# Performance work log

Measured on AMD Instinct MI355X. Metric: run time of the kernel, lower is better.

Reference implementation:

```python
"""Hybrid decoder trunk: DEPTH layers of a parallel-head-group token mixer, memory cross-attention and a convolutional gated MLP.

Each layer (pre-RMSNorm residual sub-layers):
  1. parallel head-group mixer: ONE combined input projection D_MODEL -> IN_WIDTH whose columns are partitioned into
     [pool channels | attn q | attn k | attn v | RG-LRU x-branch | RG-LRU gate branch];
     mixer A (multi-scale causal pooling, 4 channel groups, windows 2/4/8/16),
     mixer B (causal dilated sliding-window attention, (128,1),(512,4),(2048,16), QK-norm + ALiBi,
              patterns merged by their softmax denominators),
     mixer C (Griffin recurrent branch: width-4 causal depthwise conv -> RG-LRU, times GeLU gate branch);
     outputs concatenated over head groups (256 + 384 + 384 = D_MODEL) -> ONE output projection.
  2. cross-attention (4 heads, QK-norm, no positional bias) into 256 memory tokens.
  3. gated MLP with width-3 causal depthwise conv between up-projection and GeLU.

Inputs: x (BATCH, SEQ, D_MODEL) f32, mem (BATCH, 256, D_MODEL) f32, per-layer parameters stacked along a leading DEPTH axis.
Output: (BATCH, SEQ, D_MODEL).
"""
import jax, jax.numpy as jnp
from jax import lax

D_MODEL = 1024
BATCH = 32
SEQ = 2048
DEPTH = 4

MEM_LEN = 256
POOL_WIDTH = D_MODEL // 4
POOL_GROUPS = 4
POOL_WINDOWS = (2, 4, 8, 16)
HEAD_DIM = 64
ATTN_WIDTH = 3 * D_MODEL // 8
ATTN_HEADS = ATTN_WIDTH // HEAD_DIM
DILATED_PATTERNS = ((128, 1), (512, 4), (2048, 16))
ATTN_BLOCK = 128
LRU_WIDTH = 3 * D_MODEL // 8
LRU_BLOCKS = 6
LRU_CONV = 4
LRU_C = 8.0
MIX_WIDTH = POOL_WIDTH + ATTN_WIDTH + LRU_WIDTH
IN_WIDTH = POOL_WIDTH + 3 * ATTN_WIDTH + 2 * LRU_WIDTH
MEM_HEADS = 4
MEM_HEAD_DIM = D_MODEL // MEM_HEADS
D_FF = 2816
FFN_CONV = 3
EPS = 1e-6


def rmsnorm(x, g):
    xf = x.astype(jnp.float32)
    xf = xf * lax.rsqrt(jnp.mean(xf * xf, axis=-1, keepdims=True) + EPS)
    return (xf * g.astype(jnp.float32)).astype(x.dtype)


def causal_dwconv(x, w, b):
    K = w.shape[0]
    S = x.shape[1]
    xp = jnp.pad(x, ((0, 0), (K - 1, 0), (0, 0)))
    out = b
    for k in range(K):
        out = out + w[k] * xp[:, K - 1 - k:K - 1 - k + S]
    return out


def alibi_slopes(n):
    return jnp.asarray([2.0 ** (-8.0 * (h + 1) / n) for h in range(n)], dtype=jnp.float32)


def pool_mixer(u, pool_w, pool_scale):
    B, S, _ = u.shape
    gw = POOL_WIDTH // POOL_GROUPS
    uf = u.astype(jnp.float32)
    csum = jnp.cumsum(uf, axis=1)
    cp = jnp.concatenate([jnp.zeros_like(csum[:, :1]), csum], axis=1)
    outs = []
    for g, w in enumerate(POOL_WINDOWS):
        sl = slice(g * gw, (g + 1) * gw)
        end = cp[:, 1:, sl]
        start = jnp.concatenate([jnp.zeros((B, w - 1, gw), jnp.float32), cp[:, :S - w + 1, sl]], axis=1)
        count = jnp.minimum(jnp.arange(1, S + 1), w).astype(jnp.float32)[None, :, None]
        outs.append((end - start) / count - uf[:, :, sl])
    pooled = jnp.stack(outs, axis=2)
    mixed = jnp.einsum('bsgc,gcd->bsgd', pooled, pool_w.astype(jnp.float32)).reshape(B, S, POOL_WIDTH)
    return (mixed * pool_scale.astype(jnp.float32)).astype(u.dtype)


def sliding_window_attn(q, k, v, slopes_step, window):
    N, L, H, hd = q.shape
    Q = ATTN_BLOCK
    nb = -(-L // Q)
    Lp = nb * Q
    pad = ((0, 0), (0, Lp - L), (0, 0), (0, 0))
    q, k, v = jnp.pad(q, pad), jnp.pad(k, pad), jnp.pad(v, pad)
    qb = q.reshape(N, nb, Q, H, hd)

    def with_prev(t):
        cur = t.reshape(N, nb, Q, H, hd)
        prev = jnp.concatenate([jnp.zeros_like(cur[:, :1]), cur[:, :-1]], axis=1)
        return jnp.concatenate([prev, cur], axis=2)

    kb, vb = with_prev(k), with_prev(v)
    s = jnp.einsum('nbqhd,nbkhd->nbhqk', qb, kb) * (hd ** -0.5)
    dist = Q + jnp.arange(Q)[:, None] - jnp.arange(2 * Q)[None, :]
    key_pos = jnp.arange(nb)[:, None] * Q - Q + jnp.arange(2 * Q)[None, :]
    valid = ((dist >= 0) & (dist <= window))[None, :, :] & (key_pos >= 0)[:, None, :]
    s = s - slopes_step[:, None, None] * dist.astype(jnp.float32)
    s = jnp.where(valid[None, :, None], s, -jnp.inf)
    m = jnp.max(s, axis=-1, keepdims=True)
    p = jnp.exp(s - m)
    den = jnp.sum(p, axis=-1, keepdims=True)
    o = jnp.einsum('nbhqk,nbkhd->nbqhd', p, vb) / jnp.transpose(den, (0, 1, 3, 2, 4))
    lse = jnp.transpose((m + jnp.log(den))[..., 0], (0, 1, 3, 2))
    return o.reshape(N, Lp, H, hd)[:, :L], lse.reshape(N, Lp, H)[:, :L]


def dilated_attention(q, k, v, slopes):
    B, S, H, hd = q.shape
    outs, lses = [], []
    for window, d in DILATED_PATTERNS:
        L = S // d

        def to_sub(t):
            return t.reshape(B, L, d, H, hd).transpose(0, 2, 1, 3, 4).reshape(B * d, L, H, hd)

        o, lse = sliding_window_attn(to_sub(q), to_sub(k), to_sub(v), slopes * d, window // d)
        outs.append(o.reshape(B, d, L, H, hd).transpose(0, 2, 1, 3, 4).reshape(B, S, H, hd))
        lses.append(lse.reshape(B, d, L, H).transpose(0, 2, 1, 3).reshape(B, S, H))
    wts = jax.nn.softmax(jnp.stack(lses, axis=0), axis=0)
    return jnp.sum(wts[..., None] * jnp.stack(outs, axis=0), axis=0)


def rg_lru(x, w_a, b_a, w_x, b_x, lam):
    B, S, C = x.shape
    xb = x.reshape(B, S, LRU_BLOCKS, C // LRU_BLOCKS)
    r = jax.nn.sigmoid(jnp.einsum('bsgc,gcd->bsgd', xb, w_a.astype(jnp.float32)).reshape(B, S, C) + b_a.astype(jnp.float32))
    i = jax.nn.sigmoid(jnp.einsum('bsgc,gcd->bsgd', xb, w_x.astype(jnp.float32)).reshape(B, S, C) + b_x.astype(jnp.float32))
    log_a = -LRU_C * r * jax.nn.softplus(-lam.astype(jnp.float32))
    a = jnp.exp(log_a)
    bterm = jnp.sqrt(-jnp.expm1(2.0 * log_a)) * (i * x)

    def combine(c1, c2):
        a1, b1 = c1
        a2, b2 = c2
        return a1 * a2, a2 * b1 + b2

    _, h = lax.associative_scan(combine, (a, bterm), axis=1)
    return h


def mixer_block(h, w_in, pool_w, pool_scale, q_gain, k_gain, lru_conv_w, lru_conv_b,
                lru_wa, lru_ba, lru_wx, lru_bx, lru_lambda, w_out, slopes):
    B, S, _ = h.shape
    P, A, R = POOL_WIDTH, ATTN_WIDTH, LRU_WIDTH
    proj = jnp.einsum('bsd,de->bse', h, w_in)
    u_pool, q, k, v, x_lru, y_lru = jnp.split(proj, [P, P + A, P + 2 * A, P + 3 * A, P + 3 * A + R], axis=-1)
    out_pool = pool_mixer(u_pool, pool_w, pool_scale)
    qh = rmsnorm(q.reshape(B, S, ATTN_HEADS, HEAD_DIM), q_gain).astype(jnp.float32)
    kh = rmsnorm(k.reshape(B, S, ATTN_HEADS, HEAD_DIM), k_gain).astype(jnp.float32)
    vh = v.reshape(B, S, ATTN_HEADS, HEAD_DIM).astype(jnp.float32)
    out_attn = dilated_attention(qh, kh, vh, slopes).reshape(B, S, A).astype(h.dtype)
    xc = causal_dwconv(x_lru, lru_conv_w, lru_conv_b).astype(jnp.float32)
    hr = rg_lru(xc, lru_wa, lru_ba, lru_wx, lru_bx, lru_lambda)
    out_lru = (hr * jax.nn.gelu(y_lru.astype(jnp.float32))).astype(h.dtype)
    mixed = jnp.concatenate([out_pool, out_attn, out_lru], axis=-1)
    return jnp.einsum('bse,ed->bsd', mixed, w_out)


def memory_attn(h, mem_n, w_q, w_kv, qg, kg, w_o):
    B, S, _ = h.shape
    M = mem_n.shape[1]
    q = rmsnorm(jnp.einsum('bsd,de->bse', h, w_q).reshape(B, S, MEM_HEADS, MEM_HEAD_DIM), qg)
    k, v = jnp.split(jnp.einsum('bmd,de->bme', mem_n, w_kv), 2, axis=-1)
    k = rmsnorm(k.reshape(B, M, MEM_HEADS, MEM_HEAD_DIM), kg)
    v = v.reshape(B, M, MEM_HEADS, MEM_HEAD_DIM)
    s = jnp.einsum('bshd,bmhd->bhsm', q.astype(jnp.float32), k.astype(jnp.float32)) * (MEM_HEAD_DIM ** -0.5)
    p = jax.nn.softmax(s, axis=-1)
    o = jnp.einsum('bhsm,bmhd->bshd', p, v.astype(jnp.float32)).reshape(B, S, D_MODEL).astype(h.dtype)
    return jnp.einsum('bse,ed->bsd', o, w_o)


def conv_ffn(h, w_up, conv_w, conv_b, w_down):
    g, u = jnp.split(jnp.einsum('bsd,df->bsf', h, w_up), 2, axis=-1)
    g = causal_dwconv(g, conv_w, conv_b)
    return jnp.einsum('bsf,fd->bsd', jax.nn.gelu(g) * u, w_down)


def setup_inputs(seed: int = 0) -> dict:
    key = jax.random.key(seed)
    ks = jax.random.split(key, 32)
    L = DEPTH
    gw = POOL_WIDTH // POOL_GROUPS
    bw = LRU_WIDTH // LRU_BLOCKS

    def nrm(k, shape, scale):
        return jax.random.normal(k, shape, jnp.float32) * scale

    a0 = jax.random.uniform(ks[14], (L, LRU_WIDTH), jnp.float32, 0.9, 0.999)
    return {
        'x': nrm(ks[0], (BATCH, SEQ, D_MODEL), 1.0),
        'mem': nrm(ks[1], (BATCH, MEM_LEN, D_MODEL), 1.0),
        'norm_mix': 1.0 + nrm(ks[2], (L, D_MODEL), 0.1),
        'w_in': nrm(ks[3], (L, D_MODEL, IN_WIDTH), D_MODEL ** -0.5),
        'pool_w': nrm(ks[4], (L, POOL_GROUPS, gw, gw), gw ** -0.5),
        'pool_scale': 1.0 + nrm(ks[5], (L, POOL_WIDTH), 0.1),
        'q_gain': 1.0 + nrm(ks[6], (L, HEAD_DIM), 0.1),
        'k_gain': 1.0 + nrm(ks[7], (L, HEAD_DIM), 0.1),
        'lru_conv_w': nrm(ks[8], (L, LRU_CONV, LRU_WIDTH), LRU_CONV ** -0.5),
        'lru_conv_b': nrm(ks[9], (L, LRU_WIDTH), 0.02),
        'lru_wa': nrm(ks[10], (L, LRU_BLOCKS, bw, bw), bw ** -0.5),
        'lru_ba': nrm(ks[11], (L, LRU_WIDTH), 0.02),
        'lru_wx': nrm(ks[12], (L, LRU_BLOCKS, bw, bw), bw ** -0.5),
        'lru_bx': nrm(ks[13], (L, LRU_WIDTH), 0.02),
        'lru_lambda': jnp.log(a0) - jnp.log1p(-a0),
        'w_out': nrm(ks[15], (L, MIX_WIDTH, D_MODEL), MIX_WIDTH ** -0.5),
        'norm_mem': 1.0 + nrm(ks[16], (L, D_MODEL), 0.1),
        'norm_memkv': 1.0 + nrm(ks[17], (L, D_MODEL), 0.1),
        'w_q_mem': nrm(ks[18], (L, D_MODEL, D_MODEL), D_MODEL ** -0.5),
        'w_kv_mem': nrm(ks[19], (L, D_MODEL, 2 * D_MODEL), D_MODEL ** -0.5),
        'mq_gain': 1.0 + nrm(ks[20], (L, MEM_HEAD_DIM), 0.1),
        'mk_gain': 1.0 + nrm(ks[21], (L, MEM_HEAD_DIM), 0.1),
        'w_o_mem': nrm(ks[22], (L, D_MODEL, D_MODEL), D_MODEL ** -0.5),
        'norm_ffn': 1.0 + nrm(ks[23], (L, D_MODEL), 0.1),
        'w_up': nrm(ks[24], (L, D_MODEL, 2 * D_FF), D_MODEL ** -0.5),
        'ffn_conv_w': nrm(ks[25], (L, FFN_CONV, D_FF), FFN_CONV ** -0.5),
        'ffn_conv_b': nrm(ks[26], (L, D_FF), 0.02),
        'w_down': nrm(ks[27], (L, D_FF, D_MODEL), D_FF ** -0.5),
    }


def reference(x, mem, norm_mix, w_in, pool_w, pool_scale, q_gain, k_gain, lru_conv_w, lru_conv_b,
              lru_wa, lru_ba, lru_wx, lru_bx, lru_lambda, w_out, norm_mem, norm_memkv, w_q_mem,
              w_kv_mem, mq_gain, mk_gain, w_o_mem, norm_ffn, w_up, ffn_conv_w, ffn_conv_b, w_down):
    slopes = alibi_slopes(ATTN_HEADS)
    h = x
    for l in range(DEPTH):
        h = h + mixer_block(rmsnorm(h, norm_mix[l]), w_in[l], pool_w[l], pool_scale[l], q_gain[l], k_gain[l],
                            lru_conv_w[l], lru_conv_b[l], lru_wa[l], lru_ba[l], lru_wx[l], lru_bx[l],
                            lru_lambda[l], w_out[l], slopes)
        h = h + memory_attn(rmsnorm(h, norm_mem[l]), rmsnorm(mem, norm_memkv[l]), w_q_mem[l], w_kv_mem[l],
                            mq_gain[l], mk_gain[l], w_o_mem[l])
        h = h + conv_ffn(rmsnorm(h, norm_ffn[l]), w_up[l], ffn_conv_w[l], ffn_conv_b[l], w_down[l])
    return h
```

## Files before the change

kernel.hip:

```cpp
#include <hip/hip_runtime.h>
#include <hip/hip_cooperative_groups.h>
#include <cstdio>
#include <cstdint>
namespace cg = cooperative_groups;
namespace pg8 {
#define PG8_LAS __attribute__((address_space(3)))
typedef unsigned short bf16_t;
typedef short bf16x8 __attribute__((ext_vector_type(8)));
typedef float f32x4 __attribute__((ext_vector_type(4)));
typedef unsigned u32x4 __attribute__((ext_vector_type(4)));
constexpr int BM = 256, BK = 64, HALF = 128, HTB = HALF * BK * 2  , STAGE_BYTES = 8 * HTB, NXCD = 8, WGM = 8;

__host__ __device__ __forceinline__ int lds_byte(int r, int c) { const int st = (r >> 4) * 2 + (c >> 5), rr = r & 15, cc = c & 31, ob = rr * 64 + cc * 2; return st * 1024 + (ob ^ (((ob >> 9) & 1) << 5)); }
__host__ __device__ __forceinline__ void stage_rc(int b, int& R, int& C) { const int st = b / 1024, sb = b % 1024, swz = sb ^ (((sb >> 9) & 1) << 5); R = (st >> 1) * 16 + swz / 64; C = (st & 1) * 32 + (swz % 64) / 2; }
__host__ __device__ __forceinline__ int perm32(int rho) { const int n = rho >> 4, i = rho & 15; return 8 * (i >> 2) + 4 * n + (i & 3); }

struct Unit { int pm, pn; };
struct Gemm { const bf16_t* A; const bf16_t* Bt; int M, N, K; };

struct StaticOrder {
    int nM, nN, nwg, G, c;
    __host__ __device__ void init(int M, int N, int G_, int c_) { nM = M / BM; nN = N / BM; nwg = nM * nN; G = G_; c = c_; }
    __host__ __device__ bool next(int i, Unit& u) const {
        const long L = (long)i * G + c; if (L >= nwg) return false;
        int wgid = (int)L; { const int q = nwg / NXCD, r = nwg % NXCD, xcd = wgid % NXCD, off = wgid / NXCD; wgid = (xcd < r ? xcd * (q + 1) : r * (q + 1) + (xcd - r) * q) + off; }
        const int nig = WGM * nN, gid = wgid / nig, fm = gid * WGM, gsz = (nM - fm) < WGM ? (nM - fm) : WGM;
        u.pm = fm + ((wgid % nig) % gsz); u.pn = (wgid % nig) / gsz; return true;
    }
    __device__ __forceinline__ void a_ready(const Unit&) const {}
    __device__ __forceinline__ void done(const Unit&) const {}
};

__device__ __forceinline__ unsigned cvt_pk_bf16(float lo, float hi) { unsigned r; asm volatile("v_cvt_pk_bf16_f32 %0, %1, %2" : "=v"(r) : "v"(lo), "v"(hi)); return r; }
typedef float f32x2 __attribute__((ext_vector_type(2)));
template <class Epi, class Sched, bool ALIGN_EPI = false, bool SP2 = false>
__device__ __forceinline__ void gemm_phase(PG8_LAS unsigned char* lds, const Gemm g, const Sched& S, const Epi& E) {
    int tid_ = threadIdx.x; asm volatile("" : "+v"(tid_));
    const int tid = tid_, wid = __builtin_amdgcn_readfirstlane(tid >> 6), lane = tid & 63, wr = wid >> 2, wc = wid & 3, fr = lane & 15, fq = lane >> 4;
    const int K = g.K, nt = K / BK;
    unsigned voffA[2], voffB[2];
#pragma unroll
    for (int i = 0; i < 2; ++i) { int R, C; stage_rc(tid * 16 + i * 8192, R, C); const int Rb = Epi::PERM ? ((R & ~31) + perm32(R & 31)) : R;
        voffA[i] = (unsigned)(R * K + C) * 2u; voffB[i] = (unsigned)(Rb * K + C) * 2u; }
    const size_t kstep = (size_t)(BK * 2);
    const size_t hstep = (size_t)HALF * K * 2;
    const size_t tstep = 2 * hstep;
    const unsigned ldsw = (unsigned)wid * 1024u;
    const int aoff = lds_byte(wr * 64 + fr, fq * 8), boff = lds_byte(wc * 32 + fr, fq * 8);
#define PG8_SA(b, h) (((b) * 2 + (h)) * HTB)
#define PG8_SB(b, h) ((4 + (b) * 2 + (h)) * HTB)
#define PG8_STAGE(bufoff, gbase, voff) do { _Pragma("unroll") for (int _i = 0; _i < 2; ++_i) \
        __builtin_amdgcn_global_load_lds((const unsigned*)((const char*)(gbase) + (voff)[_i]), (PG8_LAS unsigned*)(lds + (bufoff) + ldsw + _i * 8192), 16, 0, 0); } while (0)
#define PG8_LDA(dst, b, h) do { _Pragma("unroll") for (int m = 0; m < 4; ++m) _Pragma("unroll") for (int k = 0; k < 2; ++k) dst[m][k] = *(const PG8_LAS bf16x8*)(lds + PG8_SA(b, h) + aoff + m * 2048 + k * 1024); } while (0)
#define PG8_LDB(dst, b, h) do { _Pragma("unroll") for (int n = 0; n < 2; ++n) _Pragma("unroll") for (int k = 0; k < 2; ++k) dst[n][k] = *(const PG8_LAS bf16x8*)(lds + PG8_SB(b, h) + boff + n * 2048 + k * 1024); } while (0)
#define PG8_MMA(ai, bj, At, Bt) do { __builtin_amdgcn_s_setprio(1); _Pragma("unroll") for (int m = 0; m < 4; ++m) _Pragma("unroll") for (int n = 0; n < 2; ++n) _Pragma("unroll") for (int k = 0; k < 2; ++k) \
        acc[ai][bj][m][n] = __builtin_amdgcn_mfma_f32_16x16x32_bf16(Bt[n][k], At[m][k], acc[ai][bj][m][n], 0, 0, 0); __builtin_amdgcn_s_setprio(0); } while (0)
#define PG8_WAIT_V(n) asm volatile("s_waitcnt vmcnt(" #n ")" ::: "memory")
#define PG8_WAIT_L(n) asm volatile("s_waitcnt lgkmcnt(" #n ")" ::: "memory")
#define PG8_BAR __builtin_amdgcn_s_barrier()
#define PG8_SCHED __builtin_amdgcn_sched_barrier(0)
    Unit cur, nxt; int ui = 0;
    if (!S.next(0, cur)) return;
    f32x4 acc[2][2][4][2];
#pragma unroll
    for (int a = 0; a < 2; ++a)
#pragma unroll
        for (int b = 0; b < 2; ++b)
#pragma unroll
            for (int m = 0; m < 4; ++m)
#pragma unroll
                for (int n = 0; n < 2; ++n) acc[a][b][m][n] = (f32x4){0.f, 0.f, 0.f, 0.f};
    bf16x8 At[4][2], B0[2][2], B1[2][2];
    const char* cA = (const char*)g.A + (size_t)cur.pm * tstep; const char* cB = (const char*)g.Bt + (size_t)cur.pn * tstep;
    S.a_ready(cur);
    if constexpr (SP2) {
        PG8_STAGE(PG8_SB(0, 0), cB, voffB); PG8_STAGE(PG8_SB(0, 1), cB + hstep, voffB); PG8_STAGE(PG8_SA(0, 0), cA, voffA); PG8_STAGE(PG8_SA(0, 1), cA + hstep, voffA);
        if (wr == 1) PG8_BAR;
        PG8_WAIT_V(2); PG8_BAR;
        PG8_STAGE(PG8_SB(1, 0), cB + kstep, voffB); PG8_STAGE(PG8_SA(1, 0), cA + kstep, voffA); PG8_STAGE(PG8_SB(1, 1), cB + hstep + kstep, voffB);
        PG8_WAIT_V(6); PG8_BAR;
    } else {
        PG8_STAGE(PG8_SB(0, 0), cB, voffB); PG8_STAGE(PG8_SA(0, 0), cA, voffA); PG8_STAGE(PG8_SB(0, 1), cB + hstep, voffB); PG8_STAGE(PG8_SA(0, 1), cA + hstep, voffA);
        if (wr == 1) PG8_BAR;
        PG8_WAIT_V(4); PG8_BAR;
        PG8_STAGE(PG8_SB(1, 0), cB + kstep, voffB); PG8_STAGE(PG8_SA(1, 0), cA + kstep, voffA); PG8_STAGE(PG8_SB(1, 1), cB + hstep + kstep, voffB);
        PG8_WAIT_V(6); PG8_BAR;
    }
    for (;;) {
        const bool has_next = S.next(ui + 1, nxt);
        const char* nA = has_next ? (const char*)g.A + (size_t)nxt.pm * tstep : cA; const char* nB = has_next ? (const char*)g.Bt + (size_t)nxt.pn * tstep : cB;
        for (int t = 0; t < nt; t += 2) {
            const bool last = (t == nt - 2);
            const char* a1 = cA + (size_t)(t + 1) * kstep;
            const char* a2 = last ? nA : cA + (size_t)(t + 2) * kstep; const char* b2 = last ? nB : cB + (size_t)(t + 2) * kstep;
            const char* a3 = a2 + kstep; const char* b3 = b2 + kstep;
            if (last && has_next) S.a_ready(nxt);
            if constexpr (SP2) {
            PG8_LDB(B0, 0, 0); PG8_LDB(B1, 0, 1); PG8_SCHED; PG8_LDA(At, 0, 0); PG8_STAGE(PG8_SA(1, 1), a1 + hstep, voffA);
            PG8_WAIT_V(8); PG8_WAIT_L(0); PG8_BAR; PG8_MMA(0, 0, At, B0); PG8_MMA(0, 1, At, B1); PG8_BAR; PG8_SCHED;
            PG8_LDA(At, 0, 1); PG8_STAGE(PG8_SB(0, 0), b2, voffB); PG8_STAGE(PG8_SB(0, 1), b2 + hstep, voffB); PG8_STAGE(PG8_SA(0, 0), a2, voffA);
            PG8_WAIT_V(8); PG8_WAIT_L(0); PG8_BAR; PG8_MMA(1, 0, At, B0); PG8_MMA(1, 1, At, B1); PG8_BAR; PG8_SCHED;
            PG8_LDB(B0, 1, 0); PG8_LDB(B1, 1, 1); PG8_SCHED; PG8_LDA(At, 1, 0); PG8_STAGE(PG8_SA(0, 1), a2 + hstep, voffA);
            PG8_WAIT_V(8); PG8_WAIT_L(0); PG8_BAR; PG8_MMA(0, 0, At, B0); PG8_MMA(0, 1, At, B1); PG8_BAR; PG8_SCHED;
            PG8_LDA(At, 1, 1); PG8_STAGE(PG8_SB(1, 0), b3, voffB); PG8_STAGE(PG8_SB(1, 1), b3 + hstep, voffB); PG8_STAGE(PG8_SA(1, 0), a3, voffA);
            PG8_WAIT_V(8); PG8_WAIT_L(0); PG8_BAR; PG8_MMA(1, 0, At, B0); PG8_MMA(1, 1, At, B1); PG8_BAR; PG8_SCHED;
            } else {
            PG8_LDB(B0, 0, 0); PG8_SCHED; PG8_LDA(At, 0, 0); PG8_STAGE(PG8_SA(1, 1), a1 + hstep, voffA);
            PG8_WAIT_L(8); PG8_BAR; PG8_WAIT_L(0); PG8_MMA(0, 0, At, B0); PG8_BAR; PG8_SCHED;
            PG8_LDB(B1, 0, 1); PG8_STAGE(PG8_SB(0, 0), b2, voffB);
            PG8_BAR; PG8_WAIT_L(0); PG8_MMA(0, 1, At, B1); PG8_BAR;
            PG8_LDA(At, 0, 1); PG8_STAGE(PG8_SA(0, 0), a2, voffA);
            PG8_BAR; PG8_WAIT_L(0); PG8_MMA(1, 0, At, B0); PG8_BAR; PG8_SCHED;
            PG8_STAGE(PG8_SB(0, 1), b2 + hstep, voffB);
            PG8_WAIT_V(6); PG8_BAR; PG8_MMA(1, 1, At, B1); PG8_BAR;
            PG8_LDB(B0, 1, 0); PG8_SCHED; PG8_LDA(At, 1, 0); PG8_STAGE(PG8_SA(0, 1), a2 + hstep, voffA);
            PG8_WAIT_L(8); PG8_BAR; PG8_WAIT_L(0); PG8_MMA(0, 0, At, B0); PG8_BAR; PG8_SCHED;
            PG8_LDB(B1, 1, 1); PG8_STAGE(PG8_SB(1, 0), b3, voffB);
            PG8_BAR; PG8_WAIT_L(0); PG8_MMA(0, 1, At, B1); PG8_BAR;
            PG8_LDA(At, 1, 1); PG8_STAGE(PG8_SA(1, 0), a3, voffA);
            PG8_BAR; PG8_WAIT_L(0); PG8_MMA(1, 0, At, B0); PG8_BAR; PG8_SCHED;
            PG8_STAGE(PG8_SB(1, 1), b3 + hstep, voffB);
            PG8_WAIT_V(6); PG8_BAR; PG8_MMA(1, 1, At, B1); PG8_BAR;
            }
        }
        if constexpr (ALIGN_EPI) { if (wr == 0) PG8_BAR; }
        if constexpr (!Epi::AFTER_DRAIN) { E(acc, cur, wr, wc, fr, fq); S.done(cur); }
        if (!has_next) break;
#pragma unroll
        for (int a = 0; a < 2; ++a)
#pragma unroll
            for (int b = 0; b < 2; ++b)
#pragma unroll
                for (int m = 0; m < 4; ++m)
#pragma unroll
                    for (int n = 0; n < 2; ++n) acc[a][b][m][n] = (f32x4){0.f, 0.f, 0.f, 0.f};
        cur = nxt; cA = nA; cB = nB; ++ui;
        if constexpr (ALIGN_EPI) { if (wr == 1) PG8_BAR; }
    }
    PG8_WAIT_V(0);
    if constexpr (!ALIGN_EPI) { if (wr == 0) PG8_BAR; }
    PG8_BAR;
    if constexpr (Epi::AFTER_DRAIN) { E.fused(acc, cur, wr, wc, fr, fq, lds, wid, lane); S.done(cur); }
#undef PG8_SA
#undef PG8_SB
#undef PG8_STAGE
#undef PG8_LDA
#undef PG8_LDB
#undef PG8_MMA
#undef PG8_WAIT_V
#undef PG8_WAIT_L
#undef PG8_BAR
#undef PG8_SCHED
}
}

using pg8::bf16_t; using pg8::bf16x8; using pg8::f32x4; using pg8::u32x4;
typedef unsigned u32x2 __attribute__((ext_vector_type(2)));
typedef short s16x4 __attribute__((ext_vector_type(4)));
#define LAS __attribute__((address_space(3)))

constexpr int NTHREADS = 512;
constexpr int MTOK = 65536, DM = 1024, SEQ = 2048, NBATCH = 32, DEPTH = 4;
constexpr int NPROJ = 2304;
constexpr int INW = 2176;
constexpr int DFF = 2816, DFF2 = 5632;
constexpr int MEMROWS = 8192;
constexpr int MHALF = 32768;
constexpr float EPSF = 1e-6f;
constexpr float LOG2E = 1.4426950408889634f;
constexpr int LDS_BYTES = 155648;
constexpr int LDS_UNIT_OFF = 155648 - 64;
constexpr int LDS_TBL_OFF = 155648 - 512;

constexpr size_t MiB = 1u << 20;
constexpr size_t WS_CTL = 0;
constexpr size_t WS_ST = 1 * MiB;
constexpr size_t WS_STM = 5 * MiB;
constexpr size_t WS_CS = 5 * MiB + 512 * 1024;
constexpr size_t WS_KST = 6 * MiB;
constexpr size_t WS_QST = 14 * MiB;
constexpr size_t WS_MEMB = 22 * MiB;
constexpr size_t WS_W = 38 * MiB;
constexpr size_t W_LAYER = 27 * MiB;
constexpr size_t W_IN = 0, W_OUT = (size_t)(4.5 * MiB), W_Q = (size_t)(6.5 * MiB), W_O = (size_t)(8.5 * MiB), W_UP = (size_t)(10.5 * MiB), W_DOWN = (size_t)(21.5 * MiB);
constexpr size_t WS_WKV = WS_W + 4 * W_LAYER;
constexpr size_t WS_HB = 162 * MiB;
constexpr size_t WS_KV = 290 * MiB;
constexpr size_t WS_BIG = 418 * MiB;
constexpr size_t WS_PROJ = WS_BIG;
constexpr size_t WS_MIXED = WS_BIG + 288 * MiB;
constexpr size_t WS_QM = WS_MIXED + 128 * MiB;
constexpr size_t WS_GU = WS_BIG;
constexpr size_t WS_ACT = WS_BIG + 352 * MiB;
constexpr size_t WS_END = WS_QM + 128 * MiB;
static_assert(WS_WKV + 16 * MiB <= WS_HB, "ws map");
static_assert(WS_ACT + 176 * MiB <= WS_END, "ws map");

struct Args { const float* in[28]; float* out; unsigned char* ws; };
struct Ctx { LAS const unsigned long long* tbl; float* out; unsigned char* ws; };
__device__ __forceinline__ const float* inptr(const Ctx& c, int i) {
    const unsigned long long v = c.tbl[i];
    const unsigned lo = __builtin_amdgcn_readfirstlane((unsigned)v), hi = __builtin_amdgcn_readfirstlane((unsigned)(v >> 32));
    return (const float*)(((unsigned long long)hi << 32) | lo);
}

__device__ __forceinline__ float bf2f(unsigned short b) { return __uint_as_float(((unsigned)b) << 16); }
__device__ __forceinline__ float bflo(unsigned w) { return __uint_as_float(w << 16); }
__device__ __forceinline__ float bfhi(unsigned w) { return __uint_as_float(w & 0xffff0000u); }
__device__ __forceinline__ unsigned pkbf(float lo, float hi) { unsigned r; asm("v_cvt_pk_bf16_f32 %0, %1, %2" : "=v"(r) : "v"(lo), "v"(hi)); return r; }
__device__ __forceinline__ unsigned short f2bf(float f) { return (unsigned short)(pkbf(f, 0.f) & 0xffffu); }
__device__ __forceinline__ float wave_sum(float v) {
#pragma unroll
    for (int o = 1; o < 64; o <<= 1) v += __shfl_xor(v, o);
    return v;
}
__device__ __forceinline__ float sigmoidf_(float x) { return 1.0f / (1.0f + __expf(-x)); }
__device__ __forceinline__ float gelu_tanh(float x) {
    const float u = 0.7978845608028654f * (x + 0.044715f * x * x * x);
    return x / (1.0f + __expf(-2.0f * u));
}
__device__ __forceinline__ int tid_l() { int t = threadIdx.x; asm volatile("" : "+v"(t)); return t; }
__device__ __forceinline__ s16x4 vtr(LAS const unsigned char* p) {
    typedef short v4i16_t __attribute__((ext_vector_type(4)));
    return __builtin_bit_cast(s16x4, __builtin_amdgcn_ds_read_tr16_b64_v4i16((LAS v4i16_t*)p));
}

template <bool QKN> struct EpiBf {
    static constexpr bool PERM = true, AFTER_DRAIN = false;
    bf16_t* O; int ldc; const float* st; float* pst; int npg; const float* cs; const float* qg; const float* kg;
    __device__ __forceinline__ void operator()(const f32x4 (&acc)[2][2][4][2], const pg8::Unit& u, int wr, int wc, int fr, int fq) const {
        int kind = 0; const float* gsel = nullptr;
        if (QKN) { const int c0 = u.pn * 256 + 64 * wc; if (c0 >= 256 && c0 < 640) { kind = 1; gsel = qg; } else if (c0 >= 640 && c0 < 1024) { kind = 2; gsel = kg; } }
#pragma unroll
        for (int ai = 0; ai < 2; ++ai)
#pragma unroll
            for (int m = 0; m < 4; ++m) {
                const int r = u.pm * 256 + ai * 128 + wr * 64 + m * 16 + fr;
                const f32x4* sp = (const f32x4*)(st + (size_t)r * 16);
                const f32x4 s0 = sp[0], s1 = sp[1], s2 = sp[2], s3 = sp[3];
                const float ssum = ((s0[0] + s0[1]) + (s0[2] + s0[3])) + ((s1[0] + s1[1]) + (s1[2] + s1[3])) + ((s2[0] + s2[1]) + (s2[2] + s2[3])) + ((s3[0] + s3[1]) + (s3[2] + s3[3]));
                const float rs = rsqrtf(ssum * (1.0f / 1024.0f) + EPSF);
                f32x4 v[2][2];
#pragma unroll
                for (int bj = 0; bj < 2; ++bj)
#pragma unroll
                    for (int n = 0; n < 2; ++n) v[bj][n] = acc[ai][bj][m][n] * rs;
                if (QKN) {
                    if (kind != 0) {
                        float ss = 0.f;
#pragma unroll
                        for (int bj = 0; bj < 2; ++bj)
#pragma unroll
                            for (int n = 0; n < 2; ++n) ss += (v[bj][n][0] * v[bj][n][0] + v[bj][n][1] * v[bj][n][1]) + (v[bj][n][2] * v[bj][n][2] + v[bj][n][3] * v[bj][n][3]);
                        ss += __shfl_xor(ss, 16); ss += __shfl_xor(ss, 32);
                        float rn = rsqrtf(ss * (1.0f / 64.0f) + EPSF);
                        if (kind == 1) rn *= 0.125f * LOG2E;
#pragma unroll
                        for (int bj = 0; bj < 2; ++bj)
#pragma unroll
                            for (int n = 0; n < 2; ++n) { const f32x4 gv = *(const f32x4*)(gsel + 32 * bj + 8 * fq + 4 * n); v[bj][n] = v[bj][n] * rn * gv; }
                    }
                } else {
                    if (pst) {
#pragma unroll
                        for (int bj = 0; bj < 2; ++bj) {
                            float ss = (v[bj][0][0] * v[bj][0][0] + v[bj][0][1] * v[bj][0][1]) + (v[bj][0][2] * v[bj][0][2] + v[bj][0][3] * v[bj][0][3])
                                     + (v[bj][1][0] * v[bj][1][0] + v[bj][1][1] * v[bj][1][1]) + (v[bj][1][2] * v[bj][1][2] + v[bj][1][3] * v[bj][1][3]);
                            ss += __shfl_xor(ss, 16); ss += __shfl_xor(ss, 32);
                            if (fq == 0) pst[(size_t)r * npg + (u.pn * 8 + bj * 4 + wc)] = ss;
                        }
                    }
                    if (cs) {
#pragma unroll
                        for (int bj = 0; bj < 2; ++bj)
#pragma unroll
                            for (int n = 0; n < 2; ++n) { const f32x4 cv = *(const f32x4*)(cs + u.pn * 256 + bj * 128 + wc * 32 + 8 * fq + 4 * n); v[bj][n] = v[bj][n] * cv; }
                    }
                }
#pragma unroll
                for (int bj = 0; bj < 2; ++bj) {
                    const int col = QKN ? (u.pn * 256 + 64 * wc + 32 * bj + 8 * fq) : (u.pn * 256 + 128 * bj + 32 * wc + 8 * fq);
                    u32x4 w; w.x = pkbf(v[bj][0][0], v[bj][0][1]); w.y = pkbf(v[bj][0][2], v[bj][0][3]); w.z = pkbf(v[bj][1][0], v[bj][1][1]); w.w = pkbf(v[bj][1][2], v[bj][1][3]);
                    *(u32x4*)(O + (size_t)r * ldc + col) = w;
                }
                asm volatile("" ::: "memory");
            }
    }
};

struct EpiRes {
    static constexpr bool PERM = false, AFTER_DRAIN = false;
    const float* resid; float* out; bf16_t* hb; float* st;
    __device__ __forceinline__ void operator()(const f32x4 (&acc)[2][2][4][2], const pg8::Unit& u, int wr, int wc, int fr, int fq) const {
#pragma unroll
        for (int ai = 0; ai < 2; ++ai)
#pragma unroll
            for (int m = 0; m < 4; ++m) {
                const int r = u.pm * 256 + ai * 128 + wr * 64 + m * 16 + fr;
                float ss = 0.f;
#pragma unroll
                for (int bj = 0; bj < 2; ++bj)
#pragma unroll
                    for (int n = 0; n < 2; ++n) {
                        const size_t off = (size_t)r * DM + (u.pn * 256 + bj * 128 + wc * 32 + n * 16 + 4 * fq);
                        const f32x4 v = *(const f32x4*)(resid + off) + acc[ai][bj][m][n];
                        *(f32x4*)(out + off) = v;
                        u32x2 w; w.x = pkbf(v[0], v[1]); w.y = pkbf(v[2], v[3]);
                        *(u32x2*)(hb + off) = w;
                        ss += (v[0] * v[0] + v[1] * v[1]) + (v[2] * v[2] + v[3] * v[3]);
                    }
                ss += __shfl_xor(ss, 16); ss += __shfl_xor(ss, 32);
                if (fq == 0) st[(size_t)r * 16 + u.pn * 4 + wc] = ss;
                asm volatile("" ::: "memory");
            }
    }
};

template <class Epi>
__device__ __forceinline__ void run_gemm(LAS unsigned char* lds, const bf16_t* A, const bf16_t* Bt, int M, int N, int K, const Epi& E) {
    pg8::Gemm g{A, Bt, M, N, K}; pg8::StaticOrder S; S.init(M, N, (int)gridDim.x, (int)blockIdx.x);
    pg8::gemm_phase<Epi, pg8::StaticOrder, true, true>(lds, g, S, E);
}

__device__ __forceinline__ void transpose_item(const float* W, int ldw, int K, const float* gain, bf16_t* WT, int dst_row0, bool zero, LAS float* scr, int k0, int n0, int lane) {
#pragma unroll 8
    for (int i = 0; i < 32; ++i) {
        const int kk = 2 * i + (lane >> 5);
        float v = 0.f;
        if (!zero) { v = W[(size_t)(k0 + kk) * ldw + n0 + (lane & 31)]; if (gain) v *= gain[k0 + kk]; }
        scr[kk * 33 + (lane & 31)] = v;
    }
    asm volatile("s_waitcnt lgkmcnt(0)" ::: "memory");
    const int c = lane & 7;
#pragma unroll
    for (int j = 0; j < 4; ++j) {
        const int n = (lane >> 3) + 8 * j; const LAS float* s = scr + (8 * c) * 33 + n;
        u32x4 o; o.x = pkbf(s[0 * 33], s[1 * 33]); o.y = pkbf(s[2 * 33], s[3 * 33]); o.z = pkbf(s[4 * 33], s[5 * 33]); o.w = pkbf(s[6 * 33], s[7 * 33]);
        *(u32x4*)(WT + (size_t)(dst_row0 + n) * K + k0 + 8 * c) = o;
    }
    asm volatile("s_waitcnt lgkmcnt(0)" ::: "memory");
}
__device__ __forceinline__ void row_to_bf16(const float* xrow, bf16_t* orow, float* strow, int lane) {
    const f32x4* xr = (const f32x4*)xrow + lane;
    f32x4 v[4]; float s = 0.f;
#pragma unroll
    for (int j = 0; j < 4; ++j) { v[j] = xr[64 * j]; s += (v[j][0] * v[j][0] + v[j][1] * v[j][1]) + (v[j][2] * v[j][2] + v[j][3] * v[j][3]); }
    s = wave_sum(s);
    u32x2* o8 = (u32x2*)orow + lane;
#pragma unroll
    for (int j = 0; j < 4; ++j) { u32x2 w; w.x = pkbf(v[j][0], v[j][1]); w.y = pkbf(v[j][2], v[j][3]); o8[64 * j] = w; }
    if (lane < 16) strow[lane] = (lane == 0) ? s : 0.f;
}
__device__ __forceinline__ void phase_prologue(const Ctx& a, LAS unsigned char* lds) {
    const int tid = tid_l(), lane = tid & 63, wave = tid >> 6;
    LAS float* scr = (LAS float*)(lds + wave * 16384);
    const int gw = blockIdx.x * 8 + wave, NGW = gridDim.x * 8;
    unsigned char* ws = a.ws;
    constexpr int I_IN = 16 * 72, I_SQ = 16 * 32, I_UP = 16 * 176, I_DN = 44 * 32, I_KV = 16 * 64;
    constexpr int I_LAYER = I_IN + 3 * I_SQ + I_UP + I_DN + I_KV;
    for (int it = gw; it < DEPTH * I_LAYER; it += NGW) {
        const int l = it / I_LAYER; int r = it % I_LAYER;
        bf16_t* wl = (bf16_t*)(ws + WS_W + (size_t)l * W_LAYER);
        if (r < I_IN) {
            const int kb = r / 72, nb = r % 72, n0 = nb * 32;
            const int dst = (n0 & ~255) + 128 * ((n0 >> 5) & 1) + 32 * ((n0 >> 6) & 3);
            transpose_item(inptr(a, 3) + (size_t)l * DM * INW, INW, DM, inptr(a, 2) + l * DM, (bf16_t*)((unsigned char*)wl + W_IN), dst, n0 >= INW, scr, kb * 64, n0, lane);
            continue;
        }
        r -= I_IN;
        if (r < I_SQ) { transpose_item(inptr(a, 15) + (size_t)l * DM * DM, DM, DM, nullptr, (bf16_t*)((unsigned char*)wl + W_OUT), (r % 32) * 32, false, scr, (r / 32) * 64, (r % 32) * 32, lane); continue; }
        r -= I_SQ;
        if (r < I_SQ) { transpose_item(inptr(a, 18) + (size_t)l * DM * DM, DM, DM, inptr(a, 16) + l * DM, (bf16_t*)((unsigned char*)wl + W_Q), (r % 32) * 32, false, scr, (r / 32) * 64, (r % 32) * 32, lane); continue; }
        r -= I_SQ;
        if (r < I_SQ) { transpose_item(inptr(a, 22) + (size_t)l * DM * DM, DM, DM, nullptr, (bf16_t*)((unsigned char*)wl + W_O), (r % 32) * 32, false, scr, (r / 32) * 64, (r % 32) * 32, lane); continue; }
        r -= I_SQ;
        if (r < I_UP) { transpose_item(inptr(a, 24) + (size_t)l * DM * DFF2, DFF2, DM, inptr(a, 23) + l * DM, (bf16_t*)((unsigned char*)wl + W_UP), (r % 176) * 32, false, scr, (r / 176) * 64, (r % 176) * 32, lane); continue; }
        r -= I_UP;
        if (r < I_DN) { transpose_item(inptr(a, 27) + (size_t)l * DFF * DM, DM, DFF, nullptr, (bf16_t*)((unsigned char*)wl + W_DOWN), (r % 32) * 32, false, scr, (r / 32) * 64, (r % 32) * 32, lane); continue; }
        r -= I_DN;
        transpose_item(inptr(a, 19) + (size_t)l * DM * 2048, 2048, DM, inptr(a, 17) + l * DM, (bf16_t*)(ws + WS_WKV), l * 2048 + (r % 64) * 32, false, scr, (r / 64) * 64, (r % 64) * 32, lane);
    }
    for (int i = blockIdx.x * NTHREADS + tid; i < DEPTH * DM; i += gridDim.x * NTHREADS) { const int l = i >> 10, dd = i & 255; ((float*)(ws + WS_CS))[i] = inptr(a, 20)[l * 256 + dd] * inptr(a, 21)[l * 256 + dd] * (0.0625f * LOG2E); }
    for (int m = gw; m < MTOK; m += NGW) row_to_bf16(inptr(a, 0) + (size_t)m * DM, (bf16_t*)(ws + WS_HB) + (size_t)m * DM, (float*)(ws + WS_ST) + (size_t)m * 16, lane);
    for (int m = gw; m < MEMROWS; m += NGW) row_to_bf16(inptr(a, 1) + (size_t)m * DM, (bf16_t*)(ws + WS_MEMB) + (size_t)m * DM, (float*)(ws + WS_STM) + (size_t)m * 16, lane);
}

__device__ __forceinline__ void lru_unit(const Ctx& a, int l, int b, int g, LAS unsigned char* lds) {
    const int tid = tid_l(), lane = tid & 63, wave = tid >> 6, l15 = lane & 15, gq = lane >> 4;
    LAS unsigned char* XT = lds;
    LAS unsigned char* XCB = lds + 19008;
    LAS float* XCF = (LAS float*)(lds + 37440);
    LAS float* AA = (LAS float*)(lds + 70208);
    LAS float* BB = (LAS float*)(lds + 102976);
    LAS unsigned char* WT = lds + 135744;
    const bf16_t* proj = (const bf16_t*)(a.ws + WS_PROJ) + (size_t)b * SEQ * NPROJ;
    bf16_t* mixed = (bf16_t*)(a.ws + WS_MIXED) + (size_t)b * SEQ * DM;
    const float* wa = inptr(a, 10) + ((size_t)l * 6 + g) * 4096; const float* wx = inptr(a, 12) + ((size_t)l * 6 + g) * 4096;
    for (int k = 0; k < 16; ++k) {
        const int idx = tid + 512 * k, which = idx >> 12, cp = (idx >> 6) & 63, c = idx & 63;
        const float v = which ? wx[cp * 64 + c] : wa[cp * 64 + c];
        *(LAS unsigned short*)(WT + (which * 64 + c) * 144 + cp * 2) = f2bf(v);
    }
    const int cch = tid & 63, ch = g * 64 + cch;
    float cw[4];
#pragma unroll
    for (int j = 0; j < 4; ++j) cw[j] = inptr(a, 8)[((size_t)l * 4 + j) * 384 + ch];
    const float cb = inptr(a, 9)[l * 384 + ch];
    float gba[4], gbx[4], gsp[4];
#pragma unroll
    for (int nt = 0; nt < 4; ++nt) {
        const int c2 = l * 384 + g * 64 + 16 * nt + l15;
        gba[nt] = inptr(a, 11)[c2]; gbx[nt] = inptr(a, 13)[c2];
        const float z = -inptr(a, 14)[c2];
        gsp[nt] = 8.0f * (fmaxf(z, 0.f) + log1pf(__expf(-fabsf(z))));
    }
    float hcar = 0.f;
    const bf16_t* xsrc = proj + 1408 + g * 64;
    const bf16_t* ysrc = proj + 1792 + g * 64;
    u32x4 xr[3];
#pragma unroll
    for (int k = 0; k < 3; ++k) {
        const int idx = tid + 512 * k, row = idx >> 3, cv = idx & 7, tok = row - 3;
        xr[k] = (idx < 1048 && tok >= 0) ? *(const u32x4*)(xsrc + (size_t)tok * NPROJ + cv * 8) : (u32x4){0u, 0u, 0u, 0u};
    }
#pragma unroll 1
    for (int ck = 0; ck < 16; ++ck) {
        const int t0 = ck * 128;
#pragma unroll
        for (int k = 0; k < 3; ++k) { const int idx = tid + 512 * k, row = idx >> 3, cv = idx & 7; if (idx < 1048) *(LAS u32x4*)(XT + row * 144 + cv * 16) = xr[k]; }
        u32x4 yr[2];
#pragma unroll
        for (int k = 0; k < 2; ++k) { const int idx = tid + 512 * k, row = idx >> 3, cv = idx & 7; yr[k] = *(const u32x4*)(ysrc + (size_t)(t0 + row) * NPROJ + cv * 8); }
        if (ck < 15) {
#pragma unroll
            for (int k = 0; k < 3; ++k) {
                const int idx = tid + 512 * k, row = idx >> 3, cv = idx & 7, tok = t0 + 128 - 3 + row;
                xr[k] = (idx < 1048) ? *(const u32x4*)(xsrc + (size_t)tok * NPROJ + cv * 8) : (u32x4){0u, 0u, 0u, 0u};
            }
        }
        __syncthreads();
#pragma unroll 4
        for (int k = 0; k < 16; ++k) {
            const int t = (tid >> 6) + 8 * k;
            float xc = cb;
#pragma unroll
            for (int j = 0; j < 4; ++j) xc += cw[j] * bf2f(*(LAS const unsigned short*)(XT + (t + 3 - j) * 144 + cch * 2));
            XCF[t * 64 + cch] = xc;
            *(LAS unsigned short*)(XCB + t * 144 + cch * 2) = f2bf(xc);
        }
        __syncthreads();
        {
            f32x4 acc[8];
#pragma unroll
            for (int nt = 0; nt < 8; ++nt) acc[nt] = (f32x4){0.f, 0.f, 0.f, 0.f};
#pragma unroll
            for (int ks = 0; ks < 2; ++ks) {
                const bf16x8 af = *(LAS const bf16x8*)(XCB + (16 * wave + l15) * 144 + (32 * ks + 8 * gq) * 2);
#pragma unroll
                for (int nt = 0; nt < 8; ++nt) {
                    const bf16x8 bfr = *(LAS const bf16x8*)(WT + (16 * nt + l15) * 144 + (32 * ks + 8 * gq) * 2);
                    acc[nt] = __builtin_amdgcn_mfma_f32_16x16x32_bf16(af, bfr, acc[nt], 0, 0, 0);
                }
            }
#pragma unroll
            for (int nt = 0; nt < 4; ++nt)
#pragma unroll
                for (int rg = 0; rg < 4; ++rg) {
                    const int t = 16 * wave + 4 * gq + rg, c = 16 * nt + l15;
                    const float r = sigmoidf_(acc[nt][rg] + gba[nt]), ig = sigmoidf_(acc[nt + 4][rg] + gbx[nt]);
                    const float la = -r * gsp[nt];
                    const float av = __expf(la);
                    const float xcv = XCF[t * 64 + c];
                    AA[t * 64 + c] = av;
                    BB[t * 64 + c] = sqrtf(fmaxf(-expm1f(2.0f * la), 0.f)) * (ig * xcv);
                }
        }
        __syncthreads();
        if (wave == 0) {
#pragma unroll 16
            for (int t = 0; t < 128; ++t) { hcar = AA[t * 64 + lane] * hcar + BB[t * 64 + lane]; BB[t * 64 + lane] = hcar; }
        }
        __syncthreads();
#pragma unroll
        for (int k = 0; k < 2; ++k) {
            const int idx = tid + 512 * k, row = idx >> 3, cv = idx & 7;
            const f32x4 h0 = *(LAS const f32x4*)(BB + row * 64 + cv * 8), h1 = *(LAS const f32x4*)(BB + row * 64 + cv * 8 + 4);
            u32x4 w;
            w.x = pkbf(h0[0] * gelu_tanh(bflo(yr[k].x)), h0[1] * gelu_tanh(bfhi(yr[k].x)));
            w.y = pkbf(h0[2] * gelu_tanh(bflo(yr[k].y)), h0[3] * gelu_tanh(bfhi(yr[k].y)));
            w.z = pkbf(h1[0] * gelu_tanh(bflo(yr[k].z)), h1[1] * gelu_tanh(bfhi(yr[k].z)));
            w.w = pkbf(h1[2] * gelu_tanh(bflo(yr[k].w)), h1[3] * gelu_tanh(bfhi(yr[k].w)));
            *(u32x4*)(mixed + (size_t)(t0 + row) * DM + 640 + g * 64 + cv * 8) = w;
        }
    }
}

__device__ __forceinline__ void pool_unit(const Ctx& a, int l, int b, int tc, LAS unsigned char* lds) {
    const int tid = tid_l();
    LAS float* U = (LAS float*)lds;
    LAS float* P = (LAS float*)(lds + 80896);
    const int t0 = tc * 64;
    const bf16_t* proj = (const bf16_t*)(a.ws + WS_PROJ) + (size_t)b * SEQ * NPROJ;
    bf16_t* mixed = (bf16_t*)(a.ws + WS_MIXED) + (size_t)b * SEQ * DM;
    for (int k = 0; k < 40; ++k) {
        const int idx = tid + 512 * k;
        if (idx < 79 * 256) { const int tt = idx >> 8, c = idx & 255, t = t0 - 15 + tt; U[idx] = (t >= 0) ? bf2f(proj[(size_t)t * NPROJ + c]) : 0.f; }
    }
    __syncthreads();
    {
        const int c = tid & 255, half = tid >> 8, g = c >> 6, w = 2 << g;
        for (int q = 0; q < 32; ++q) {
            const int tt = half * 32 + q, t = t0 + tt;
            float s = 0.f;
            for (int j = 0; j < w; ++j) s += U[(tt + 15 - j) * 256 + c];
            const float cnt = (float)((t + 1 < w) ? (t + 1) : w);
            P[tt * 256 + c] = s / cnt - U[(tt + 15) * 256 + c];
        }
    }
    __syncthreads();
    {
        const int dcol = tid & 255, half = tid >> 8, g = dcol >> 6, dc = dcol & 63;
        const float* pw = inptr(a, 4) + ((size_t)l * 4 + g) * 4096 + dc;
        float w[64];
#pragma unroll
        for (int c = 0; c < 64; ++c) w[c] = pw[c * 64];
        const float sc = inptr(a, 5)[l * 256 + dcol];
        for (int q = 0; q < 32; ++q) {
            const int tt = half * 32 + q;
            const LAS f32x4* pr = (const LAS f32x4*)(P + tt * 256 + g * 64);
            float acc = 0.f;
#pragma unroll
            for (int c4 = 0; c4 < 16; ++c4) { const f32x4 pv = pr[c4]; acc += pv[0] * w[4 * c4] + pv[1] * w[4 * c4 + 1] + pv[2] * w[4 * c4 + 2] + pv[3] * w[4 * c4 + 3]; }
            mixed[(size_t)(t0 + tt) * DM + dcol] = f2bf(acc * sc);
        }
    }
}

__device__ __forceinline__ void dattn_unit(const Ctx& a, int b, int h, int tb, LAS unsigned char* lds) {
    const int tid = tid_l(), lane = tid & 63, wave = tid >> 6, l15 = lane & 15, gq = lane >> 4;
    LAS float* OACC = (LAS float*)lds;
    LAS float* DEN = (LAS float*)(lds + 65536);
    LAS unsigned char* vst = lds + 66560 + wave * 4608;
    const int t0 = tb * 256;
    const bf16_t* projb = (const bf16_t*)(a.ws + WS_PROJ) + (size_t)b * SEQ * NPROJ;
    bf16_t* mixed = (bf16_t*)(a.ws + WS_MIXED) + (size_t)b * SEQ * DM;
    const float slope2 = exp2f(-8.0f * (float)(h + 1) / 6.0f) * LOG2E;
    const int trq = (l15 >> 2), trp = (l15 & 3);
#pragma unroll 1
    for (int pi = 0; pi < 3; ++pi) {
        const int d = 1 << (2 * pi);
        const float sl = slope2 * (float)d;
#pragma unroll 1
        for (int ii = 0; ii < 2; ++ii) {
            const int it = 2 * wave + ii, rr = it % d, jj = it / d, tq0 = t0 + rr + 16 * d * jj;
            const bf16_t* qrow = projb + (size_t)(tq0 + d * l15) * NPROJ + 256 + h * 64 + 8 * gq;
            const bf16x8 qf0 = *(const bf16x8*)qrow, qf1 = *(const bf16x8*)(qrow + 32);
            f32x4 o[4];
#pragma unroll
            for (int dt = 0; dt < 4; ++dt) o[dt] = (f32x4){0.f, 0.f, 0.f, 0.f};
            float den = 0.f;
#pragma unroll 1
            for (int pp = 0; pp < 5; ++pp) {
#pragma unroll
                for (int ps = 0; ps < 4; ++ps) {
                    const int idx = ps * 64 + lane, row = idx >> 3, chk = idx & 7, kt = 2 * pp + (row >> 4);
                    int tk = tq0 + d * (16 * (kt - 8) + (row & 15)); tk = tk < 0 ? 0 : (tk > SEQ - 1 ? SEQ - 1 : tk);
                    const u32x4 vv = *(const u32x4*)(projb + (size_t)tk * NPROJ + 1024 + h * 64 + chk * 8);
                    *(LAS u32x4*)(vst + row * 144 + chk * 16) = vv;
                }
                float p[2][4];
#pragma unroll
                for (int T = 0; T < 2; ++T) {
                    const int kt = 2 * pp + T;
                    if (kt == 9) { p[T][0] = 0.f; p[T][1] = 0.f; p[T][2] = 0.f; p[T][3] = 0.f; continue; }
                    int tk = tq0 + d * (16 * (kt - 8) + l15); tk = tk < 0 ? 0 : tk;
                    const bf16_t* krow = projb + (size_t)tk * NPROJ + 640 + h * 64 + 8 * gq;
                    const bf16x8 k0 = *(const bf16x8*)krow, k1 = *(const bf16x8*)(krow + 32);
                    f32x4 s = __builtin_amdgcn_mfma_f32_16x16x32_bf16(k0, qf0, (f32x4){0.f, 0.f, 0.f, 0.f}, 0, 0, 0);
                    s = __builtin_amdgcn_mfma_f32_16x16x32_bf16(k1, qf1, s, 0, 0, 0);
#pragma unroll
                    for (int rg = 0; rg < 4; ++rg) {
                        const int dist = l15 + 128 - 16 * kt - 4 * gq - rg;
                        const int tkk = tq0 + d * (l15 - dist);
                        const bool valid = (dist >= 0) && (dist <= 128) && (tkk >= 0);
                        const float pv = valid ? __builtin_amdgcn_exp2f(s[rg] - sl * (float)dist) : 0.f;
                        p[T][rg] = pv; den += pv;
                    }
                }
                u32x4 pw; pw.x = pkbf(p[0][0], p[0][1]); pw.y = pkbf(p[0][2], p[0][3]); pw.z = pkbf(p[1][0], p[1][1]); pw.w = pkbf(p[1][2], p[1][3]);
                const bf16x8 pfrag = __builtin_bit_cast(bf16x8, pw);
#pragma unroll
                for (int dt = 0; dt < 4; ++dt) {
                    const s16x4 lo = vtr(vst + (4 * gq + trq) * 144 + (16 * dt + 4 * trp) * 2);
                    const s16x4 hi = vtr(vst + (16 + 4 * gq + trq) * 144 + (16 * dt + 4 * trp) * 2);
                    const bf16x8 vf = (bf16x8){lo[0], lo[1], lo[2], lo[3], hi[0], hi[1], hi[2], hi[3]};
                    o[dt] = __builtin_amdgcn_mfma_f32_16x16x32_bf16(pfrag, vf, o[dt], 0, 0, 0);
                }
            }
            den += __shfl_xor(den, 16); den += __shfl_xor(den, 32);
#pragma unroll
            for (int dt = 0; dt < 4; ++dt)
#pragma unroll
                for (int rg = 0; rg < 4; ++rg) {
                    const int tl = (tq0 - t0) + d * (4 * gq + rg), idx = tl * 64 + 16 * dt + l15;
                    if (pi == 0) OACC[idx] = o[dt][rg]; else OACC[idx] += o[dt][rg];
                }
            if (gq == 0) { const int tl = (tq0 - t0) + d * l15; if (pi == 0) DEN[tl] = den; else DEN[tl] += den; }
        }
        __syncthreads();
    }
    for (int k = 0; k < 32; ++k) {
        const int idx = tid + 512 * k, tl = idx >> 6, dc = idx & 63;
        mixed[(size_t)(t0 + tl) * DM + 256 + h * 64 + dc] = f2bf(OACC[idx] / DEN[tl]);
    }
}

__device__ __forceinline__ void phase_mixers(const Ctx& a, int l, LAS unsigned char* lds) {
    unsigned* ctr = (unsigned*)(a.ws + WS_CTL) + 64 * l;
    LAS int* sun = (LAS int*)(lds + LDS_UNIT_OFF);
    constexpr int N_LRU = 192, N_ATT = 1536, N_POOL = 1024;
    for (;;) {
        __syncthreads();
        if (threadIdx.x == 0) *sun = (int)atomicAdd(ctr, 1u);
        __syncthreads();
        const int u = *sun;
        if (u >= N_LRU + N_ATT + N_POOL) break;
        if (u < N_LRU) lru_unit(a, l, u / 6, u % 6, lds);
        else if (u < N_LRU + N_ATT) { const int v = u - N_LRU; dattn_unit(a, v / 48, (v % 48) / 8, v % 8, lds); }
        else { const int v = u - N_LRU - N_ATT; pool_unit(a, l, v / 32, v % 32, lds); }
    }
}

__device__ __forceinline__ void phase_xattn(const Ctx& a, int l, LAS unsigned char* lds) {
    const int tid = tid_l(), lane = tid & 63, wave = tid >> 6, l15 = lane & 15, gq = lane >> 4;
    LAS unsigned char* KL = lds;
    LAS unsigned char* VL = lds + 16896;
    LAS float* RK = (LAS float*)(lds + 34304);
    const bf16_t* qm = (const bf16_t*)(a.ws + WS_QM);
    const float* qst = (const float*)(a.ws + WS_QST);
    const bf16_t* kv = (const bf16_t*)(a.ws + WS_KV);
    const float* kst = (const float*)(a.ws + WS_KST);
    bf16_t* om = (bf16_t*)(a.ws + WS_MIXED);
    const int trq = (l15 >> 2), trp = (l15 & 3);
    for (int xu = blockIdx.x; xu < NBATCH * 4 * 16; xu += gridDim.x) {
        const int b = xu >> 6, h = (xu >> 4) & 3, qb = xu & 15;
        __syncthreads();
        if (tid < 256) {
            const f32x4* kp = (const f32x4*)(kst + (size_t)(b * 256 + tid) * 256 + l * 64 + h * 8);
            const f32x4 k0 = kp[0], k1 = kp[1];
            RK[tid] = rsqrtf((((k0[0] + k0[1]) + (k0[2] + k0[3])) + ((k1[0] + k1[1]) + (k1[2] + k1[3]))) * (1.0f / 256.0f) + EPSF);
        }
        const size_t qrow = (size_t)b * SEQ + qb * 128 + wave * 16 + l15;
        bf16x8 qf[8];
#pragma unroll
        for (int ks = 0; ks < 8; ++ks) qf[ks] = *(const bf16x8*)(qm + qrow * DM + h * 256 + 32 * ks + 8 * gq);
        float rq;
        { const f32x4* qp = (const f32x4*)(qst + qrow * 32 + h * 8); const f32x4 q0 = qp[0], q1 = qp[1];
          rq = rsqrtf((((q0[0] + q0[1]) + (q0[2] + q0[3])) + ((q1[0] + q1[1]) + (q1[2] + q1[3]))) * (1.0f / 256.0f) + EPSF); }
        f32x4 o[16];
#pragma unroll
        for (int dt = 0; dt < 16; ++dt) o[dt] = (f32x4){0.f, 0.f, 0.f, 0.f};
        float den = 0.f;
#pragma unroll 1
        for (int c = 0; c < 8; ++c) {
            __syncthreads();
#pragma unroll
            for (int k = 0; k < 2; ++k) {
                const int idx = tid + 512 * k, row = idx >> 5, chk = idx & 31;
                const bf16_t* src = kv + (size_t)(b * 256 + 32 * c + row) * 8192 + l * 2048 + h * 256 + chk * 8;
                const u32x4 kk = *(const u32x4*)src, vv = *(const u32x4*)(src + 1024);
                *(LAS u32x4*)(KL + row * 528 + chk * 16) = kk;
                *(LAS u32x4*)(VL + row * 544 + chk * 16) = vv;
            }
            __syncthreads();
            float p[2][4];
#pragma unroll
            for (int T = 0; T < 2; ++T) {
                f32x4 s = (f32x4){0.f, 0.f, 0.f, 0.f};
#pragma unroll
                for (int ks = 0; ks < 8; ++ks) {
                    const bf16x8 kf = *(LAS const bf16x8*)(KL + (16 * T + l15) * 528 + (32 * ks + 8 * gq) * 2);
                    s = __builtin_amdgcn_mfma_f32_16x16x32_bf16(kf, qf[ks], s, 0, 0, 0);
                }
                const f32x4 rk4 = *(LAS const f32x4*)(RK + 32 * c + 16 * T + 4 * gq);
#pragma unroll
                for (int rg = 0; rg < 4; ++rg) { const float pv = __builtin_amdgcn_exp2f(s[rg] * rq * rk4[rg]); p[T][rg] = pv; den += pv; }
            }
            u32x4 pw; pw.x = pkbf(p[0][0], p[0][1]); pw.y = pkbf(p[0][2], p[0][3]); pw.z = pkbf(p[1][0], p[1][1]); pw.w = pkbf(p[1][2], p[1][3]);
            const bf16x8 pfrag = __builtin_bit_cast(bf16x8, pw);
#pragma unroll
            for (int dt = 0; dt < 16; ++dt) {
                const s16x4 lo = vtr(VL + (4 * gq + trq) * 544 + (16 * dt + 4 * trp) * 2);
                const s16x4 hi = vtr(VL + (16 + 4 * gq + trq) * 544 + (16 * dt + 4 * trp) * 2);
                const bf16x8 vf = (bf16x8){lo[0], lo[1], lo[2], lo[3], hi[0], hi[1], hi[2], hi[3]};
                o[dt] = __builtin_amdgcn_mfma_f32_16x16x32_bf16(pfrag, vf, o[dt], 0, 0, 0);
            }
        }
        den += __shfl_xor(den, 16); den += __shfl_xor(den, 32);
        float inv[4];
#pragma unroll
        for (int rg = 0; rg < 4; ++rg) inv[rg] = 1.0f / __shfl(den, 4 * gq + rg);
        const size_t orow0 = (size_t)b * SEQ + qb * 128 + wave * 16 + 4 * gq;
#pragma unroll
        for (int dt = 0; dt < 16; ++dt)
#pragma unroll
            for (int rg = 0; rg < 4; ++rg) om[(orow0 + rg) * DM + h * 256 + 16 * dt + l15] = f2bf(o[dt][rg] * inv[rg]);
    }
}

__device__ __forceinline__ void phase_act(const Ctx& a, int l) {
    const bf16_t* gu = (const bf16_t*)(a.ws + WS_GU);
    bf16_t* act = (bf16_t*)(a.ws + WS_ACT);
    const float* cw = inptr(a, 25) + (size_t)l * 3 * DFF; const float* cb = inptr(a, 26) + (size_t)l * DFF;
    const int total = MHALF * (DFF / 8);
    for (int idx = blockIdx.x * NTHREADS + threadIdx.x; idx < total; idx += gridDim.x * NTHREADS) {
        const int row = idx / (DFF / 8), f0 = (idx % (DFF / 8)) * 8, tl = row & (SEQ - 1);
        const bf16_t* gp = gu + (size_t)row * DFF2 + f0;
        const u32x4 g0 = *(const u32x4*)gp;
        const u32x4 g1 = (tl >= 1) ? *(const u32x4*)(gp - DFF2) : (u32x4){0u, 0u, 0u, 0u};
        const u32x4 g2 = (tl >= 2) ? *(const u32x4*)(gp - 2 * DFF2) : (u32x4){0u, 0u, 0u, 0u};
        const u32x4 uu = *(const u32x4*)(gp + DFF);
        float r[8];
#pragma unroll
        for (int j = 0; j < 4; ++j) {
            const int f = f0 + 2 * j;
            const float c0 = cb[f] + cw[f] * bflo(g0[j]) + cw[DFF + f] * bflo(g1[j]) + cw[2 * DFF + f] * bflo(g2[j]);
            const float c1 = cb[f + 1] + cw[f + 1] * bfhi(g0[j]) + cw[DFF + f + 1] * bfhi(g1[j]) + cw[2 * DFF + f + 1] * bfhi(g2[j]);
            r[2 * j] = gelu_tanh(c0) * bflo(uu[j]); r[2 * j + 1] = gelu_tanh(c1) * bfhi(uu[j]);
        }
        u32x4 w; w.x = pkbf(r[0], r[1]); w.y = pkbf(r[2], r[3]); w.z = pkbf(r[4], r[5]); w.w = pkbf(r[6], r[7]);
        *(u32x4*)(act + (size_t)row * DFF + f0) = w;
    }
}

__global__ void __launch_bounds__(NTHREADS, 2) trunk_fwd(Args ka) {
    extern __shared__ __attribute__((aligned(16))) unsigned char lds_raw[];
    LAS unsigned char* lds = (LAS unsigned char*)lds_raw;
    cg::grid_group grid = cg::this_grid();
    {
        LAS unsigned long long* tw = (LAS unsigned long long*)(lds + LDS_TBL_OFF);
        if (threadIdx.x == 0) {
#pragma unroll
            for (int i = 0; i < 28; ++i) tw[i] = (unsigned long long)ka.in[i];
        }
        __syncthreads();
    }
    Ctx a; a.tbl = (LAS const unsigned long long*)(lds + LDS_TBL_OFF); a.out = ka.out; a.ws = ka.ws;
    unsigned char* ws = a.ws;
    bf16_t* hb = (bf16_t*)(ws + WS_HB);
    float* st = (float*)(ws + WS_ST);

    phase_prologue(a, lds);
    grid.sync();
    {
        EpiBf<false> E{(bf16_t*)(ws + WS_KV), 8192, (const float*)(ws + WS_STM), (float*)(ws + WS_KST), 256, nullptr, nullptr, nullptr};
        run_gemm(lds, (const bf16_t*)(ws + WS_MEMB), (const bf16_t*)(ws + WS_WKV), MEMROWS, 8192, DM, E);
    }
    for (int l = 0; l < DEPTH; ++l) {
        const unsigned char* wl = ws + WS_W + (size_t)l * W_LAYER;
        {
            EpiBf<true> E{(bf16_t*)(ws + WS_PROJ), NPROJ, st, nullptr, 0, nullptr, inptr(a, 6) + l * 64, inptr(a, 7) + l * 64};
            run_gemm(lds, hb, (const bf16_t*)(wl + W_IN), MTOK, NPROJ, DM, E);
        }
        grid.sync();
        phase_mixers(a, l, lds);
        grid.sync();
        {
            EpiRes E{l == 0 ? inptr(a, 0) : a.out, a.out, hb, st};
            run_gemm(lds, (const bf16_t*)(ws + WS_MIXED), (const bf16_t*)(wl + W_OUT), MTOK, DM, DM, E);
        }
        grid.sync();
        {
            EpiBf<false> E{(bf16_t*)(ws + WS_QM), DM, st, (float*)(ws + WS_QST), 32, (const float*)(ws + WS_CS) + l * 1024, nullptr, nullptr};
            run_gemm(lds, hb, (const bf16_t*)(wl + W_Q), MTOK, DM, DM, E);
        }
        grid.sync();
        phase_xattn(a, l, lds);
        grid.sync();
        {
            EpiRes E{a.out, a.out, hb, st};
            run_gemm(lds, (const bf16_t*)(ws + WS_MIXED), (const bf16_t*)(wl + W_O), MTOK, DM, DM, E);
        }
        grid.sync();
        for (int hf = 0; hf < 2; ++hf) {
            {
                EpiBf<false> E{(bf16_t*)(ws + WS_GU), DFF2, st + (size_t)hf * MHALF * 16, nullptr, 0, nullptr, nullptr, nullptr};
                run_gemm(lds, hb + (size_t)hf * MHALF * DM, (const bf16_t*)(wl + W_UP), MHALF, DFF2, DM, E);
            }
            grid.sync();
            phase_act(a, l);
            grid.sync();
            {
                float* oh = a.out + (size_t)hf * MHALF * DM;
                EpiRes E{oh, oh, hb + (size_t)hf * MHALF * DM, st + (size_t)hf * MHALF * 16};
                run_gemm(lds, (const bf16_t*)(ws + WS_ACT), (const bf16_t*)(wl + W_DOWN), MHALF, DM, DFF, E);
            }
            grid.sync();
        }
    }
}

extern "C" void kernel_launch(void* const* d_in, const int* in_sizes, int n_in, void* d_out, int out_size, void* d_ws, size_t ws_size, hipStream_t stream) {
    static int grid = 0;
    if (grid == 0) {
        if (n_in != 28 || in_sizes[0] != MTOK * DM || out_size != MTOK * DM || ws_size < WS_END) {
            fprintf(stderr, "kernel_launch: unexpected shapes (n_in %d, in0 %d, out %d, ws %zu; need ws >= %zu); nothing launched\n", n_in, n_in > 0 ? in_sizes[0] : -1, out_size, ws_size, (size_t)WS_END);
            grid = -1; return;
        }
        int dev = 0, cus = 0, per_cu = 0;
        hipGetDevice(&dev);
        hipDeviceGetAttribute(&cus, hipDeviceAttributeMultiprocessorCount, dev);
        if (hipFuncSetAttribute((const void*)trunk_fwd, hipFuncAttributeMaxDynamicSharedMemorySize, LDS_BYTES) != hipSuccess) { fprintf(stderr, "kernel_launch: hipFuncSetAttribute failed\n"); grid = -1; return; }
        if (hipOccupancyMaxActiveBlocksPerMultiprocessor(&per_cu, (const void*)trunk_fwd, NTHREADS, LDS_BYTES) != hipSuccess || per_cu < 1) { fprintf(stderr, "kernel_launch: occupancy query says %d blocks per CU\n", per_cu); per_cu = 1; }
        (void)hipGetLastError();
        grid = cus;
    }
    if (grid < 0) return;
    (void)hipMemsetAsync((char*)d_ws + WS_CTL, 0, 4096, stream);
    Args a{};
    for (int i = 0; i < 28; ++i) a.in[i] = (const float*)d_in[i];
    a.out = (float*)d_out; a.ws = (unsigned char*)d_ws;
    void* args[] = {&a};
    hipError_t e = hipLaunchCooperativeKernel((const void*)trunk_fwd, dim3(grid), dim3(NTHREADS), args, LDS_BYTES, stream);
    if (e != hipSuccess) fprintf(stderr, "cooperative launch failed: %s (grid %d)\n", hipGetErrorString(e), grid);
}
```

Baseline: 16.17 ms.

## Prefetch K/V into registers in dilated attention and cut VGPR/SGPR pressure helpers

In the dilated sliding-window attention unit, the K fragments (six-deep ring) and V tiles (double buffer) are now loaded into registers ahead of use, and the tile loop is fully unrolled. Blocks whose keys all fall before the sequence start skip their MFMA and softmax work. Separately, thread IDs are derived from a uniform wave index plus mbcnt, LDS base pointers are pinned to scalar registers, and shuffles use ds_bpermute directly. The aim is to hide global-load latency and trim register use, at the cost of more live VGPRs for the prefetch buffers and possible occupancy loss.

New measurement: 15.62 ms. 3.4% less time.

```diff
diff --git a/kernel.hip b/kernel.hip
--- a/kernel.hip
+++ b/kernel.hip
@@ -34,8 +34,8 @@
 __device__ __forceinline__ unsigned cvt_pk_bf16(float lo, float hi) { unsigned r; asm volatile("v_cvt_pk_bf16_f32 %0, %1, %2" : "=v"(r) : "v"(lo), "v"(hi)); return r; }
 typedef float f32x2 __attribute__((ext_vector_type(2)));
 template <class Epi, class Sched, bool ALIGN_EPI = false, bool SP2 = false>
-__device__ __forceinline__ void gemm_phase(PG8_LAS unsigned char* lds, const Gemm g, const Sched& S, const Epi& E) {
-    int tid_ = threadIdx.x; asm volatile("" : "+v"(tid_));
+__device__ __forceinline__ void gemm_phase(int tid_in, PG8_LAS unsigned char* lds, const Gemm g, const Sched& S, const Epi& E) {
+    int tid_ = tid_in; asm volatile("" : "+v"(tid_));
     const int tid = tid_, wid = __builtin_amdgcn_readfirstlane(tid >> 6), lane = tid & 63, wr = wid >> 2, wc = wid & 3, fr = lane & 15, fq = lane >> 4;
     const int K = g.K, nt = K / BK;
     unsigned voffA[2], voffB[2];
@@ -197,7 +197,7 @@
 static_assert(WS_ACT + 176 * MiB <= WS_END, "ws map");
 
 struct Args { const float* in[28]; float* out; unsigned char* ws; };
-struct Ctx { LAS const unsigned long long* tbl; float* out; unsigned char* ws; };
+struct Ctx { LAS const unsigned long long* tbl; float* out; unsigned char* ws; int wv; };
 __device__ __forceinline__ const float* inptr(const Ctx& c, int i) {
     const unsigned long long v = c.tbl[i];
     const unsigned lo = __builtin_amdgcn_readfirstlane((unsigned)v), hi = __builtin_amdgcn_readfirstlane((unsigned)(v >> 32));
@@ -209,9 +209,11 @@
 __device__ __forceinline__ float bfhi(unsigned w) { return __uint_as_float(w & 0xffff0000u); }
 __device__ __forceinline__ unsigned pkbf(float lo, float hi) { unsigned r; asm("v_cvt_pk_bf16_f32 %0, %1, %2" : "=v"(r) : "v"(lo), "v"(hi)); return r; }
 __device__ __forceinline__ unsigned short f2bf(float f) { return (unsigned short)(pkbf(f, 0.f) & 0xffffu); }
-__device__ __forceinline__ float wave_sum(float v) {
-#pragma unroll
-    for (int o = 1; o < 64; o <<= 1) v += __shfl_xor(v, o);
+__device__ __forceinline__ float shx(float v, int lane, int m) { return __int_as_float(__builtin_amdgcn_ds_bpermute((lane ^ m) << 2, __float_as_int(v))); }
+__device__ __forceinline__ float shi(float v, int src) { return __int_as_float(__builtin_amdgcn_ds_bpermute(src << 2, __float_as_int(v))); }
+__device__ __forceinline__ float wave_sum(float v, int lane) {
+#pragma unroll
+    for (int o = 1; o < 64; o <<= 1) v += shx(v, lane, o);
     return v;
 }
 __device__ __forceinline__ float sigmoidf_(float x) { return 1.0f / (1.0f + __expf(-x)); }
@@ -219,7 +221,8 @@
     const float u = 0.7978845608028654f * (x + 0.044715f * x * x * x);
     return x / (1.0f + __expf(-2.0f * u));
 }
-__device__ __forceinline__ int tid_l() { int t = threadIdx.x; asm volatile("" : "+v"(t)); return t; }
+__device__ __forceinline__ LAS unsigned char* lds_l(LAS unsigned char* p) { unsigned v = (unsigned)(uintptr_t)p; asm volatile("" : "+s"(v)); return (LAS unsigned char*)(uintptr_t)v; }
+__device__ __forceinline__ int tid_w(int wv) { int t = (wv << 6) + (int)__builtin_amdgcn_mbcnt_hi(~0u, __builtin_amdgcn_mbcnt_lo(~0u, 0u)); asm volatile("" : "+v"(t)); return t; }
 __device__ __forceinline__ s16x4 vtr(LAS const unsigned char* p) {
     typedef short v4i16_t __attribute__((ext_vector_type(4)));
     return __builtin_bit_cast(s16x4, __builtin_amdgcn_ds_read_tr16_b64_v4i16((LAS v4i16_t*)p));
@@ -252,7 +255,7 @@
                         for (int bj = 0; bj < 2; ++bj)
 #pragma unroll
                             for (int n = 0; n < 2; ++n) ss += (v[bj][n][0] * v[bj][n][0] + v[bj][n][1] * v[bj][n][1]) + (v[bj][n][2] * v[bj][n][2] + v[bj][n][3] * v[bj][n][3]);
-                        ss += __shfl_xor(ss, 16); ss += __shfl_xor(ss, 32);
+                        ss += shx(ss, fq * 16 + fr, 16); ss += shx(ss, fq * 16 + fr, 32);
                         float rn = rsqrtf(ss * (1.0f / 64.0f) + EPSF);
                         if (kind == 1) rn *= 0.125f * LOG2E;
 #pragma unroll
@@ -266,7 +269,7 @@
                         for (int bj = 0; bj < 2; ++bj) {
                             float ss = (v[bj][0][0] * v[bj][0][0] + v[bj][0][1] * v[bj][0][1]) + (v[bj][0][2] * v[bj][0][2] + v[bj][0][3] * v[bj][0][3])
                                      + (v[bj][1][0] * v[bj][1][0] + v[bj][1][1] * v[bj][1][1]) + (v[bj][1][2] * v[bj][1][2] + v[bj][1][3] * v[bj][1][3]);
-                            ss += __shfl_xor(ss, 16); ss += __shfl_xor(ss, 32);
+                            ss += shx(ss, fq * 16 + fr, 16); ss += shx(ss, fq * 16 + fr, 32);
                             if (fq == 0) pst[(size_t)r * npg + (u.pn * 8 + bj * 4 + wc)] = ss;
                         }
                     }
@@ -309,7 +312,7 @@
                         *(u32x2*)(hb + off) = w;
                         ss += (v[0] * v[0] + v[1] * v[1]) + (v[2] * v[2] + v[3] * v[3]);
                     }
-                ss += __shfl_xor(ss, 16); ss += __shfl_xor(ss, 32);
+                ss += shx(ss, fq * 16 + fr, 16); ss += shx(ss, fq * 16 + fr, 32);
                 if (fq == 0) st[(size_t)r * 16 + u.pn * 4 + wc] = ss;
                 asm volatile("" ::: "memory");
             }
@@ -317,9 +320,9 @@
 };
 
 template <class Epi>
-__device__ __forceinline__ void run_gemm(LAS unsigned char* lds, const bf16_t* A, const bf16_t* Bt, int M, int N, int K, const Epi& E) {
+__device__ __forceinline__ void run_gemm(int wv, LAS unsigned char* lds, const bf16_t* A, const bf16_t* Bt, int M, int N, int K, const Epi& E) {
     pg8::Gemm g{A, Bt, M, N, K}; pg8::StaticOrder S; S.init(M, N, (int)gridDim.x, (int)blockIdx.x);
-    pg8::gemm_phase<Epi, pg8::StaticOrder, true, true>(lds, g, S, E);
+    pg8::gemm_phase<Epi, pg8::StaticOrder, true, true>(tid_w(wv), lds_l(lds), g, S, E);
 }
 
 __device__ __forceinline__ void transpose_item(const float* W, int ldw, int K, const float* gain, bf16_t* WT, int dst_row0, bool zero, LAS float* scr, int k0, int n0, int lane) {
@@ -345,14 +348,15 @@
     f32x4 v[4]; float s = 0.f;
 #pragma unroll
     for (int j = 0; j < 4; ++j) { v[j] = xr[64 * j]; s += (v[j][0] * v[j][0] + v[j][1] * v[j][1]) + (v[j][2] * v[j][2] + v[j][3] * v[j][3]); }
-    s = wave_sum(s);
+    s = wave_sum(s, lane);
     u32x2* o8 = (u32x2*)orow + lane;
 #pragma unroll
     for (int j = 0; j < 4; ++j) { u32x2 w; w.x = pkbf(v[j][0], v[j][1]); w.y = pkbf(v[j][2], v[j][3]); o8[64 * j] = w; }
     if (lane < 16) strow[lane] = (lane == 0) ? s : 0.f;
 }
 __device__ __forceinline__ void phase_prologue(const Ctx& a, LAS unsigned char* lds) {
-    const int tid = tid_l(), lane = tid & 63, wave = tid >> 6;
+    lds = lds_l(lds);
+    const int tid = tid_w(a.wv), lane = tid & 63, wave = tid >> 6;
     LAS float* scr = (LAS float*)(lds + wave * 16384);
     const int gw = blockIdx.x * 8 + wave, NGW = gridDim.x * 8;
     unsigned char* ws = a.ws;
@@ -386,7 +390,8 @@
 }
 
 __device__ __forceinline__ void lru_unit(const Ctx& a, int l, int b, int g, LAS unsigned char* lds) {
-    const int tid = tid_l(), lane = tid & 63, wave = tid >> 6, l15 = lane & 15, gq = lane >> 4;
+    lds = lds_l(lds);
+    const int tid = tid_w(a.wv), lane = tid & 63, wave = tid >> 6, l15 = lane & 15, gq = lane >> 4;
     LAS unsigned char* XT = lds;
     LAS unsigned char* XCB = lds + 19008;
     LAS float* XCF = (LAS float*)(lds + 37440);
@@ -496,7 +501,8 @@
 }
 
 __device__ __forceinline__ void pool_unit(const Ctx& a, int l, int b, int tc, LAS unsigned char* lds) {
-    const int tid = tid_l();
+    lds = lds_l(lds);
+    const int tid = tid_w(a.wv);
     LAS float* U = (LAS float*)lds;
     LAS float* P = (LAS float*)(lds + 80896);
     const int t0 = tc * 64;
@@ -537,7 +543,8 @@
 }
 
 __device__ __forceinline__ void dattn_unit(const Ctx& a, int b, int h, int tb, LAS unsigned char* lds) {
-    const int tid = tid_l(), lane = tid & 63, wave = tid >> 6, l15 = lane & 15, gq = lane >> 4;
+    lds = lds_l(lds);
+    const int tid = tid_w(a.wv), lane = tid & 63, wave = tid >> 6, l15 = lane & 15, gq = lane >> 4;
     LAS float* OACC = (LAS float*)lds;
     LAS float* DEN = (LAS float*)(lds + 65536);
     LAS unsigned char* vst = lds + 66560 + wave * 4608;
@@ -553,37 +560,54 @@
 #pragma unroll 1
         for (int ii = 0; ii < 2; ++ii) {
             const int it = 2 * wave + ii, rr = it % d, jj = it / d, tq0 = t0 + rr + 16 * d * jj;
-            const bf16_t* qrow = projb + (size_t)(tq0 + d * l15) * NPROJ + 256 + h * 64 + 8 * gq;
-            const bf16x8 qf0 = *(const bf16x8*)qrow, qf1 = *(const bf16x8*)(qrow + 32);
+            const unsigned char* pbytes = (const unsigned char*)projb;
+            const unsigned qoff = (unsigned)(tq0 + d * l15) * (unsigned)(NPROJ * 2) + (unsigned)((256 + h * 64 + 8 * gq) * 2);
+            const bf16x8 qf0 = *(const bf16x8*)(pbytes + qoff), qf1 = *(const bf16x8*)(pbytes + qoff + 64);
+            bf16x8 kf[6][2];
+#define DATTN_KLOAD(KT) do { if ((KT) < 9) { int tk = tq0 + d * (16 * ((KT) - 8) + l15); tk = tk < 0 ? 0 : tk; \
+                const unsigned koff = (unsigned)tk * (unsigned)(NPROJ * 2) + (unsigned)((640 + h * 64 + 8 * gq) * 2); \
+                kf[(KT) % 6][0] = *(const bf16x8*)(pbytes + koff); kf[(KT) % 6][1] = *(const bf16x8*)(pbytes + koff + 64); } } while (0)
+            DATTN_KLOAD(0); DATTN_KLOAD(1); DATTN_KLOAD(2); DATTN_KLOAD(3); DATTN_KLOAD(4); DATTN_KLOAD(5);
+            u32x4 vreg[2][4];
+#define DATTN_VLOAD(PP) do { _Pragma("unroll") for (int ps = 0; ps < 4; ++ps) { \
+                    const int idx = ps * 64 + lane, row = idx >> 3, chk = idx & 7, kt = 2 * (PP) + (row >> 4); \
+                    int tk = tq0 + d * (16 * (kt - 8) + (row & 15)); tk = tk < 0 ? 0 : (tk > SEQ - 1 ? SEQ - 1 : tk); \
+                    vreg[(PP) % 2][ps] = *(const u32x4*)(pbytes + ((unsigned)tk * (unsigned)(NPROJ * 2) + (unsigned)((1024 + h * 64 + chk * 8) * 2))); } } while (0)
+            DATTN_VLOAD(0); DATTN_VLOAD(1);
             f32x4 o[4];
 #pragma unroll
             for (int dt = 0; dt < 4; ++dt) o[dt] = (f32x4){0.f, 0.f, 0.f, 0.f};
             float den = 0.f;
-#pragma unroll 1
+            int dbase = l15 + 128 - 4 * gq; asm volatile("" : "+v"(dbase));
+            float fbase = (float)dbase; asm volatile("" : "+v"(fbase));
+#pragma unroll
             for (int pp = 0; pp < 5; ++pp) {
 #pragma unroll
-                for (int ps = 0; ps < 4; ++ps) {
-                    const int idx = ps * 64 + lane, row = idx >> 3, chk = idx & 7, kt = 2 * pp + (row >> 4);
-                    int tk = tq0 + d * (16 * (kt - 8) + (row & 15)); tk = tk < 0 ? 0 : (tk > SEQ - 1 ? SEQ - 1 : tk);
-                    const u32x4 vv = *(const u32x4*)(projb + (size_t)tk * NPROJ + 1024 + h * 64 + chk * 8);
-                    *(LAS u32x4*)(vst + row * 144 + chk * 16) = vv;
-                }
-                float p[2][4];
+                for (int ps = 0; ps < 4; ++ps) { const int idx = ps * 64 + lane, row = idx >> 3, chk = idx & 7; *(LAS u32x4*)(vst + row * 144 + chk * 16) = vreg[pp % 2][ps]; }
+                if (pp + 2 < 5) { asm volatile("" ::: "memory"); DATTN_VLOAD(pp + 2); }
+                const bool skip = (tq0 + d * (16 * (2 * pp + 1 - 8) + 15) < 0);
+                f32x4 sacc[2];
 #pragma unroll
                 for (int T = 0; T < 2; ++T) {
                     const int kt = 2 * pp + T;
-                    if (kt == 9) { p[T][0] = 0.f; p[T][1] = 0.f; p[T][2] = 0.f; p[T][3] = 0.f; continue; }
-                    int tk = tq0 + d * (16 * (kt - 8) + l15); tk = tk < 0 ? 0 : tk;
-                    const bf16_t* krow = projb + (size_t)tk * NPROJ + 640 + h * 64 + 8 * gq;
-                    const bf16x8 k0 = *(const bf16x8*)krow, k1 = *(const bf16x8*)(krow + 32);
-                    f32x4 s = __builtin_amdgcn_mfma_f32_16x16x32_bf16(k0, qf0, (f32x4){0.f, 0.f, 0.f, 0.f}, 0, 0, 0);
-                    s = __builtin_amdgcn_mfma_f32_16x16x32_bf16(k1, qf1, s, 0, 0, 0);
+                    sacc[T] = (f32x4){0.f, 0.f, 0.f, 0.f};
+                    if (kt < 9 && !skip) {
+                        sacc[T] = __builtin_amdgcn_mfma_f32_16x16x32_bf16(kf[kt % 6][0], qf0, sacc[T], 0, 0, 0);
+                        sacc[T] = __builtin_amdgcn_mfma_f32_16x16x32_bf16(kf[kt % 6][1], qf1, sacc[T], 0, 0, 0);
+                    }
+                }
+                if (pp + 3 < 5) { asm volatile("" ::: "memory"); DATTN_KLOAD(2 * pp + 6); DATTN_KLOAD(2 * pp + 7); }
+                if (skip) continue;
+                float p[2][4];
+#pragma unroll
+                for (int T = 0; T < 2; ++T) {
+                    const int kt = 2 * pp + T;
 #pragma unroll
                     for (int rg = 0; rg < 4; ++rg) {
-                        const int dist = l15 + 128 - 16 * kt - 4 * gq - rg;
+                        const int dist = dbase - (16 * kt + rg);
                         const int tkk = tq0 + d * (l15 - dist);
-                        const bool valid = (dist >= 0) && (dist <= 128) && (tkk >= 0);
-                        const float pv = valid ? __builtin_amdgcn_exp2f(s[rg] - sl * (float)dist) : 0.f;
+                        const bool valid = (kt < 9) && (dist >= 0) && (dist <= 128) && (tkk >= 0);
+                        const float pv = valid ? __builtin_amdgcn_exp2f(sacc[T][rg] - sl * (fbase - (float)(16 * kt + rg))) : 0.f;
                         p[T][rg] = pv; den += pv;
                     }
                 }
@@ -597,7 +621,7 @@
                     o[dt] = __builtin_amdgcn_mfma_f32_16x16x32_bf16(pfrag, vf, o[dt], 0, 0, 0);
                 }
             }
-            den += __shfl_xor(den, 16); den += __shfl_xor(den, 32);
+            den += shx(den, lane, 16); den += shx(den, lane, 32);
 #pragma unroll
             for (int dt = 0; dt < 4; ++dt)
 #pragma unroll
@@ -617,11 +641,12 @@
 
 __device__ __forceinline__ void phase_mixers(const Ctx& a, int l, LAS unsigned char* lds) {
     unsigned* ctr = (unsigned*)(a.ws + WS_CTL) + 64 * l;
+    lds = lds_l(lds);
     LAS int* sun = (LAS int*)(lds + LDS_UNIT_OFF);
     constexpr int N_LRU = 192, N_ATT = 1536, N_POOL = 1024;
     for (;;) {
         __syncthreads();
-        if (threadIdx.x == 0) *sun = (int)atomicAdd(ctr, 1u);
+        if (tid_w(a.wv) == 0) *sun = (int)atomicAdd(ctr, 1u);
         __syncthreads();
         const int u = *sun;
         if (u >= N_LRU + N_ATT + N_POOL) break;
@@ -632,7 +657,8 @@
 }
 
 __device__ __forceinline__ void phase_xattn(const Ctx& a, int l, LAS unsigned char* lds) {
-    const int tid = tid_l(), lane = tid & 63, wave = tid >> 6, l15 = lane & 15, gq = lane >> 4;
+    lds = lds_l(lds);
+    const int tid = tid_w(a.wv), lane = tid & 63, wave = tid >> 6, l15 = lane & 15, gq = lane >> 4;
     LAS unsigned char* KL = lds;
     LAS unsigned char* VL = lds + 16896;
     LAS float* RK = (LAS float*)(lds + 34304);
@@ -696,10 +722,10 @@
                 o[dt] = __builtin_amdgcn_mfma_f32_16x16x32_bf16(pfrag, vf, o[dt], 0, 0, 0);
             }
         }
-        den += __shfl_xor(den, 16); den += __shfl_xor(den, 32);
+        den += shx(den, lane, 16); den += shx(den, lane, 32);
         float inv[4];
 #pragma unroll
-        for (int rg = 0; rg < 4; ++rg) inv[rg] = 1.0f / __shfl(den, 4 * gq + rg);
+        for (int rg = 0; rg < 4; ++rg) inv[rg] = 1.0f / shi(den, 4 * gq + rg);
         const size_t orow0 = (size_t)b * SEQ + qb * 128 + wave * 16 + 4 * gq;
 #pragma unroll
         for (int dt = 0; dt < 16; ++dt)
@@ -713,7 +739,7 @@
     bf16_t* act = (bf16_t*)(a.ws + WS_ACT);
     const float* cw = inptr(a, 25) + (size_t)l * 3 * DFF; const float* cb = inptr(a, 26) + (size_t)l * DFF;
     const int total = MHALF * (DFF / 8);
-    for (int idx = blockIdx.x * NTHREADS + threadIdx.x; idx < total; idx += gridDim.x * NTHREADS) {
+    for (int idx = blockIdx.x * NTHREADS + tid_w(a.wv); idx < total; idx += gridDim.x * NTHREADS) {
         const int row = idx / (DFF / 8), f0 = (idx % (DFF / 8)) * 8, tl = row & (SEQ - 1);
         const bf16_t* gp = gu + (size_t)row * DFF2 + f0;
         const u32x4 g0 = *(const u32x4*)gp;
@@ -745,7 +771,7 @@
         }
         __syncthreads();
     }
-    Ctx a; a.tbl = (LAS const unsigned long long*)(lds + LDS_TBL_OFF); a.out = ka.out; a.ws = ka.ws;
+    Ctx a; a.tbl = (LAS const unsigned long long*)(lds + LDS_TBL_OFF); a.out = ka.out; a.ws = ka.ws; a.wv = __builtin_amdgcn_readfirstlane((int)(threadIdx.x >> 6));
     unsigned char* ws = a.ws;
     bf16_t* hb = (bf16_t*)(ws + WS_HB);
     float* st = (float*)(ws + WS_ST);
@@ -754,38 +780,38 @@
     grid.sync();
     {
         EpiBf<false> E{(bf16_t*)(ws + WS_KV), 8192, (const float*)(ws + WS_STM), (float*)(ws + WS_KST), 256, nullptr, nullptr, nullptr};
-        run_gemm(lds, (const bf16_t*)(ws + WS_MEMB), (const bf16_t*)(ws + WS_WKV), MEMROWS, 8192, DM, E);
+        run_gemm(a.wv, lds, (const bf16_t*)(ws + WS_MEMB), (const bf16_t*)(ws + WS_WKV), MEMROWS, 8192, DM, E);
     }
     for (int l = 0; l < DEPTH; ++l) {
         const unsigned char* wl = ws + WS_W + (size_t)l * W_LAYER;
         {
             EpiBf<true> E{(bf16_t*)(ws + WS_PROJ), NPROJ, st, nullptr, 0, nullptr, inptr(a, 6) + l * 64, inptr(a, 7) + l * 64};
-            run_gemm(lds, hb, (const bf16_t*)(wl + W_IN), MTOK, NPROJ, DM, E);
+            run_gemm(a.wv, lds, hb, (const bf16_t*)(wl + W_IN), MTOK, NPROJ, DM, E);
         }
         grid.sync();
         phase_mixers(a, l, lds);
         grid.sync();
         {
             EpiRes E{l == 0 ? inptr(a, 0) : a.out, a.out, hb, st};
-            run_gemm(lds, (const bf16_t*)(ws + WS_MIXED), (const bf16_t*)(wl + W_OUT), MTOK, DM, DM, E);
+            run_gemm(a.wv, lds, (const bf16_t*)(ws + WS_MIXED), (const bf16_t*)(wl + W_OUT), MTOK, DM, DM, E);
         }
         grid.sync();
         {
             EpiBf<false> E{(bf16_t*)(ws + WS_QM), DM, st, (float*)(ws + WS_QST), 32, (const float*)(ws + WS_CS) + l * 1024, nullptr, nullptr};
-            run_gemm(lds, hb, (const bf16_t*)(wl + W_Q), MTOK, DM, DM, E);
+            run_gemm(a.wv, lds, hb, (const bf16_t*)(wl + W_Q), MTOK, DM, DM, E);
         }
         grid.sync();
         phase_xattn(a, l, lds);
         grid.sync();
         {
             EpiRes E{a.out, a.out, hb, st};
-            run_gemm(lds, (const bf16_t*)(ws + WS_MIXED), (const bf16_t*)(wl + W_O), MTOK, DM, DM, E);
+            run_gemm(a.wv, lds, (const bf16_t*)(ws + WS_MIXED), (const bf16_t*)(wl + W_O), MTOK, DM, DM, E);
         }
         grid.sync();
         for (int hf = 0; hf < 2; ++hf) {
             {
                 EpiBf<false> E{(bf16_t*)(ws + WS_GU), DFF2, st + (size_t)hf * MHALF * 16, nullptr, 0, nullptr, nullptr, nullptr};
-                run_gemm(lds, hb + (size_t)hf * MHALF * DM, (const bf16_t*)(wl + W_UP), MHALF, DFF2, DM, E);
+                run_gemm(a.wv, lds, hb + (size_t)hf * MHALF * DM, (const bf16_t*)(wl + W_UP), MHALF, DFF2, DM, E);
             }
             grid.sync();
             phase_act(a, l);
@@ -793,7 +819,7 @@
             {
                 float* oh = a.out + (size_t)hf * MHALF * DM;
                 EpiRes E{oh, oh, hb + (size_t)hf * MHALF * DM, st + (size_t)hf * MHALF * 16};
-                run_gemm(lds, (const bf16_t*)(ws + WS_ACT), (const bf16_t*)(wl + W_DOWN), MHALF, DM, DFF, E);
+                run_gemm(a.wv, lds, (const bf16_t*)(ws + WS_ACT), (const bf16_t*)(wl + W_DOWN), MHALF, DM, DFF, E);
             }
             grid.sync();
         }
```
